# Kernel tuning notes

Hardware: AMD Instinct MI355X
Metric: run time of the kernel (lower is better)

## Reference

```python
"""One inference step of a hybrid decoder trunk (DEPTH layers) serving a prompt group and a sample group with the same weights.

Per layer (post-norm, DeepNorm residual scaling, adaLN conditioning on c):
  x <- LN(alpha*x + gate0 * 0.5*SwiGLU1(mod0(x)))                      (macaron half-step FFN)
  x <- LN(alpha*x + gate1 * W_out[ GDN_heads(u) || ShortConv_groups(u) ])  u = mod1(x), one combined W_in
  x <- LN(alpha*x + gate2 * 0.5*SwiGLU2(mod2(x)))                      (macaron half-step FFN)
with mod_i(h) = h*(1+scale_i(c)) + shift_i(c).

Inputs:
  x_prompt (BATCH, SEQ, D_MODEL), x_sample (DEC_BATCH, DEC_SEQ, D_MODEL)
  state_ssm      (DEPTH, DEC_BATCH, DN_HEADS, DN_DK, DN_DV)  gated-delta recurrent matrix
  state_conv_qkv (DEPTH, DEC_BATCH, DN_CONV-1, QKV_DIM)      last 3 pre-conv q/k/v rows
  state_conv_mix (DEPTH, DEC_BATCH, SC_CONV-1, SC_WIDTH)     last 2 rows of C*(W_in x)
  c_prompt (BATCH, D_MODEL), c_sample (DEC_BATCH, D_MODEL), then per-layer weights stacked over DEPTH.
Output tuple:
  (y_prompt (BATCH, SEQ, D_MODEL), y_sample (DEC_BATCH, DEC_SEQ, D_MODEL),
   ssm_prompt (DEPTH, BATCH, DN_HEADS, DN_DK, DN_DV), conv_qkv_prompt (DEPTH, BATCH, 3, QKV_DIM),
   conv_mix_prompt (DEPTH, BATCH, 2, SC_WIDTH),
   ssm_sample (DEPTH, DEC_BATCH, DN_HEADS, DN_DK, DN_DV), conv_qkv_sample (DEPTH, DEC_BATCH, 3, QKV_DIM),
   conv_mix_sample (DEPTH, DEC_BATCH, 2, SC_WIDTH))
"""
import math
import jax, jax.numpy as jnp
from jax import lax
import numpy as np

D_MODEL = 1024
BATCH = 8
SEQ = 2048
DEPTH = 1
DEC_BATCH = 128
DEC_SEQ = 4

MIX_WIDTH = D_MODEL
DN_HEADS = 4
DN_DK = 128
DN_DV = 128
DN_WIDTH = DN_HEADS * DN_DV
SC_WIDTH = MIX_WIDTH - DN_WIDTH
DN_CONV = 4
SC_CONV = 3
CHUNK = 64
QKV_DIM = DN_HEADS * (2 * DN_DK + DN_DV)
PROJ_DIM = QKV_DIM + 2 * DN_HEADS + DN_WIDTH + 3 * SC_WIDTH
D_FF = 2816
N_SUB = 3
ALPHA = (2 * DEPTH) ** 0.25
BETA = (8 * DEPTH) ** -0.25
LN_EPS = 1e-5
RMS_EPS = 1e-6


def layer_norm(x, g, b):
    xf = x.astype(jnp.float32)
    mu = jnp.mean(xf, -1, keepdims=True)
    var = jnp.mean(jnp.square(xf - mu), -1, keepdims=True)
    return ((xf - mu) * lax.rsqrt(var + LN_EPS) * g + b).astype(x.dtype)


def swiglu(u, wg, wu, wd):
    return (jax.nn.silu(u @ wg) * (u @ wu)) @ wd


def causal_dwconv(x, buf, w):
    W = w.shape[0]
    T = x.shape[1]
    xp = jnp.concatenate([buf.astype(x.dtype), x], axis=1)
    y = sum(xp[:, j:j + T] * w[j] for j in range(W))
    return y, xp[:, xp.shape[1] - (W - 1):]


def l2norm(x):
    xf = x.astype(jnp.float32)
    return xf * lax.rsqrt(jnp.sum(xf * xf, -1, keepdims=True) + RMS_EPS)


def gated_delta_rule(q, k, v, g, beta, s0):
    """Exact chunked gated delta rule. q,k (B,T,H,DK), v (B,T,H,DV), g (log decay), beta (B,T,H),
    s0 (B,H,DK,DV). Per token: S = exp(g) S; S += k (beta (v - k^T S))^T; o = q^T S."""
    B, T, H, _ = q.shape
    C = math.gcd(T, CHUNK)
    N = T // C
    f32 = jnp.float32

    def chunks(a):
        a = a.astype(f32).reshape((B, N, C, H) + a.shape[3:])
        return jnp.moveaxis(a, 3, 1)

    q, k, v, g, beta = chunks(q), chunks(k), chunks(v), chunks(g), chunks(beta)
    gc = jnp.cumsum(g, axis=-1)
    tril = jnp.tril(jnp.ones((C, C), bool))
    strict = jnp.tril(jnp.ones((C, C), bool), -1)
    diff = gc[..., :, None] - gc[..., None, :]
    decay = jnp.where(tril, jnp.exp(jnp.where(tril, diff, 0.0)), 0.0)
    kb = k * beta[..., None]
    L = jnp.where(strict, jnp.einsum('bhnik,bhnjk->bhnij', kb, k) * decay, 0.0)
    eye = jnp.eye(C, dtype=f32)
    Tm = lax.linalg.triangular_solve(eye + L, jnp.broadcast_to(eye, L.shape),
                                     left_side=True, lower=True)
    u = jnp.einsum('bhnij,bhnjv->bhniv', Tm, v * beta[..., None])
    w = jnp.einsum('bhnij,bhnjk->bhnik', Tm, kb * jnp.exp(gc)[..., None])
    qk = jnp.where(tril, jnp.einsum('bhnik,bhnjk->bhnij', q, k) * decay, 0.0)
    q_dec = q * jnp.exp(gc)[..., None]
    k_dec = k * jnp.exp(gc[..., -1:] - gc)[..., None]
    g_last = jnp.exp(gc[..., -1])

    def step(S, xs):
        u_n, w_n, qk_n, qd_n, kd_n, gl_n = xs
        v_new = u_n - jnp.einsum('bhck,bhkv->bhcv', w_n, S)
        o = jnp.einsum('bhck,bhkv->bhcv', qd_n, S) + jnp.einsum('bhij,bhjv->bhiv', qk_n, v_new)
        S = S * gl_n[..., None, None] + jnp.einsum('bhck,bhcv->bhkv', kd_n, v_new)
        return S, o

    xs = tuple(jnp.moveaxis(a, 2, 0) for a in (u, w, qk, q_dec, k_dec, g_last))
    S, o = lax.scan(step, s0.astype(f32), xs)
    o = jnp.transpose(o, (1, 0, 3, 2, 4)).reshape(B, T, H, -1)
    return o, S.astype(s0.dtype)


def hybrid_layer(x, c, s_ssm, s_cqkv, s_cmix, w_ada, b_ada, ln_g, ln_b,
                 f1_wg, f1_wu, f1_wd, f2_wg, f2_wu, f2_wd,
                 w_in, conv_qkv_w, a_log, dt_bias, dn_norm_g, conv_mix_w, w_out):
    B, T, D = x.shape
    mod = (jax.nn.silu(c) @ w_ada + b_ada).reshape(B, N_SUB, 3, D)
    shift, scale, gate = mod[:, :, 0], mod[:, :, 1], mod[:, :, 2]

    def modulate(h, i):
        return h * (1.0 + scale[:, None, i]) + shift[:, None, i]

    def post(h, delta, i):
        return layer_norm(ALPHA * h + gate[:, None, i] * delta, ln_g[i], ln_b[i])

    x = post(x, 0.5 * swiglu(modulate(x, 0), f1_wg, f1_wu, f1_wd), 0)

    u = modulate(x, 1)
    p = u @ w_in
    cuts = np.cumsum([QKV_DIM, DN_HEADS, DN_HEADS, DN_WIDTH, SC_WIDTH, SC_WIDTH]).tolist()
    qkv, a, b, og, sc_b, sc_c, sc_h = jnp.split(p, cuts, axis=-1)

    qkv, new_cqkv = causal_dwconv(qkv, s_cqkv, conv_qkv_w)
    qkv = jax.nn.silu(qkv)
    q, k, v = jnp.split(qkv, [DN_HEADS * DN_DK, 2 * DN_HEADS * DN_DK], axis=-1)
    q = l2norm(q.reshape(B, T, DN_HEADS, DN_DK)) * (DN_DK ** -0.5)
    k = l2norm(k.reshape(B, T, DN_HEADS, DN_DK))
    v = v.reshape(B, T, DN_HEADS, DN_DV)
    beta = jax.nn.sigmoid(b.astype(jnp.float32))
    g = -jnp.exp(a_log.astype(jnp.float32)) * jax.nn.softplus(a.astype(jnp.float32) + dt_bias)
    o, new_ssm = gated_delta_rule(q, k, v, g, beta, s_ssm)
    o = o * lax.rsqrt(jnp.mean(o * o, -1, keepdims=True) + RMS_EPS) * dn_norm_g
    o = o * jax.nn.silu(og.reshape(B, T, DN_HEADS, DN_DV).astype(jnp.float32))
    o_dn = o.reshape(B, T, DN_WIDTH).astype(x.dtype)

    z = sc_c * sc_h
    zc, new_cmix = causal_dwconv(z, s_cmix, conv_mix_w)
    o_sc = sc_b * zc

    mix = jnp.concatenate([o_dn, o_sc], axis=-1) @ w_out
    x = post(x, mix, 1)

    x = post(x, 0.5 * swiglu(modulate(x, 2), f2_wg, f2_wu, f2_wd), 2)
    return x, new_ssm, new_cqkv.astype(s_cqkv.dtype), new_cmix.astype(s_cmix.dtype)


def setup_inputs(seed: int = 0) -> dict:
    key = jax.random.key(seed)
    ks = iter(jax.random.split(key, 32))
    nrm = lambda shape, s: jax.random.normal(next(ks), shape, jnp.float32) * s
    D, L = D_MODEL, DEPTH
    return {
        "x_prompt": nrm((BATCH, SEQ, D), 1.0),
        "x_sample": nrm((DEC_BATCH, DEC_SEQ, D), 1.0),
        "state_ssm": nrm((L, DEC_BATCH, DN_HEADS, DN_DK, DN_DV), 0.1),
        "state_conv_qkv": nrm((L, DEC_BATCH, DN_CONV - 1, QKV_DIM), 1.0),
        "state_conv_mix": nrm((L, DEC_BATCH, SC_CONV - 1, SC_WIDTH), 1.0),
        "c_prompt": nrm((BATCH, D), 1.0),
        "c_sample": nrm((DEC_BATCH, D), 1.0),
        "w_ada": nrm((L, D, N_SUB * 3 * D), 0.5 * D ** -0.5),
        "b_ada": nrm((L, N_SUB * 3 * D), 0.02),
        "ln_g": 1.0 + nrm((L, N_SUB, D), 0.02),
        "ln_b": nrm((L, N_SUB, D), 0.02),
        "ffn1_wg": nrm((L, D, D_FF), D ** -0.5),
        "ffn1_wu": nrm((L, D, D_FF), D ** -0.5),
        "ffn1_wd": nrm((L, D_FF, D), BETA * D_FF ** -0.5),
        "ffn2_wg": nrm((L, D, D_FF), D ** -0.5),
        "ffn2_wu": nrm((L, D, D_FF), D ** -0.5),
        "ffn2_wd": nrm((L, D_FF, D), BETA * D_FF ** -0.5),
        "w_in": nrm((L, D, PROJ_DIM), D ** -0.5),
        "conv_qkv_w": nrm((L, DN_CONV, QKV_DIM), DN_CONV ** -0.5),
        "a_log": jnp.log(jax.random.uniform(next(ks), (L, DN_HEADS), jnp.float32, 1.0, 16.0)),
        "dt_bias": nrm((L, DN_HEADS), 0.1),
        "dn_norm_g": 1.0 + nrm((L, DN_DV), 0.02),
        "conv_mix_w": nrm((L, SC_CONV, SC_WIDTH), SC_CONV ** -0.5),
        "w_out": nrm((L, MIX_WIDTH, D), BETA * MIX_WIDTH ** -0.5),
    }


def reference(x_prompt, x_sample, state_ssm, state_conv_qkv, state_conv_mix, c_prompt, c_sample,
              w_ada, b_ada, ln_g, ln_b, ffn1_wg, ffn1_wu, ffn1_wd, ffn2_wg, ffn2_wu, ffn2_wd,
              w_in, conv_qkv_w, a_log, dt_bias, dn_norm_g, conv_mix_w, w_out):
    Bp = x_prompt.shape[0]
    dt = x_prompt.dtype
    hp, hs = x_prompt, x_sample
    sp_ssm, sp_cqkv, sp_cmix = [], [], []
    ss_ssm, ss_cqkv, ss_cmix = [], [], []
    for l in range(DEPTH):
        w = (w_ada[l], b_ada[l], ln_g[l], ln_b[l], ffn1_wg[l], ffn1_wu[l], ffn1_wd[l],
             ffn2_wg[l], ffn2_wu[l], ffn2_wd[l], w_in[l], conv_qkv_w[l], a_log[l],
             dt_bias[l], dn_norm_g[l], conv_mix_w[l], w_out[l])
        z_ssm = jnp.zeros((Bp, DN_HEADS, DN_DK, DN_DV), dt)
        z_cqkv = jnp.zeros((Bp, DN_CONV - 1, QKV_DIM), dt)
        z_cmix = jnp.zeros((Bp, SC_CONV - 1, SC_WIDTH), dt)
        hp, a1, a2, a3 = hybrid_layer(hp, c_prompt, z_ssm, z_cqkv, z_cmix, *w)
        hs, b1, b2, b3 = hybrid_layer(hs, c_sample, state_ssm[l], state_conv_qkv[l],
                                      state_conv_mix[l], *w)
        sp_ssm.append(a1); sp_cqkv.append(a2); sp_cmix.append(a3)
        ss_ssm.append(b1); ss_cqkv.append(b2); ss_cmix.append(b3)
    return (hp, hs, jnp.stack(sp_ssm), jnp.stack(sp_cqkv), jnp.stack(sp_cmix),
            jnp.stack(ss_ssm), jnp.stack(ss_cqkv), jnp.stack(ss_cmix))
```

## Files before the change

kernel.hip:

```cpp
#include <hip/hip_runtime.h>
#include <cstdio>
#include <cstdint>
namespace pg8 {
#define PG8_LAS __attribute__((address_space(3)))
typedef unsigned short bf16_t;
typedef short bf16x8 __attribute__((ext_vector_type(8)));
typedef float f32x4 __attribute__((ext_vector_type(4)));
typedef unsigned u32x4 __attribute__((ext_vector_type(4)));
constexpr int BM = 256, BK = 64, HALF = 128, HTB = HALF * BK * 2  , STAGE_BYTES = 8 * HTB, NXCD = 8, WGM = 8;

__host__ __device__ __forceinline__ int lds_byte(int r, int c) { const int st = (r >> 4) * 2 + (c >> 5), rr = r & 15, cc = c & 31, ob = rr * 64 + cc * 2; return st * 1024 + (ob ^ (((ob >> 9) & 1) << 5)); }
__host__ __device__ __forceinline__ void stage_rc(int b, int& R, int& C) { const int st = b / 1024, sb = b % 1024, swz = sb ^ (((sb >> 9) & 1) << 5); R = (st >> 1) * 16 + swz / 64; C = (st & 1) * 32 + (swz % 64) / 2; }
__host__ __device__ __forceinline__ int perm32(int rho) { const int n = rho >> 4, i = rho & 15; return 8 * (i >> 2) + 4 * n + (i & 3); }

struct Unit { int pm, pn; };
struct Gemm { const bf16_t* A; const bf16_t* Bt; int M, N, K; };

struct StaticOrder {
    int nM, nN, nwg, G, c;
    __host__ __device__ void init(int M, int N, int G_, int c_) { nM = M / BM; nN = N / BM; nwg = nM * nN; G = G_; c = c_; }
    __host__ __device__ bool next(int i, Unit& u) const {
        const long L = (long)i * G + c; if (L >= nwg) return false;
        int wgid = (int)L; { const int q = nwg / NXCD, r = nwg % NXCD, xcd = wgid % NXCD, off = wgid / NXCD; wgid = (xcd < r ? xcd * (q + 1) : r * (q + 1) + (xcd - r) * q) + off; }
        const int nig = WGM * nN, gid = wgid / nig, fm = gid * WGM, gsz = (nM - fm) < WGM ? (nM - fm) : WGM;
        u.pm = fm + ((wgid % nig) % gsz); u.pn = (wgid % nig) / gsz; return true;
    }
    __device__ __forceinline__ void a_ready(const Unit&) const {}
    __device__ __forceinline__ void done(const Unit&) const {}
};

__device__ __forceinline__ unsigned cvt_pk_bf16(float lo, float hi) { unsigned r; asm volatile("v_cvt_pk_bf16_f32 %0, %1, %2" : "=v"(r) : "v"(lo), "v"(hi)); return r; }
typedef float f32x2 __attribute__((ext_vector_type(2)));
struct EpiBf16P {
    static constexpr bool PERM = true, AFTER_DRAIN = false;
    bf16_t* O; int ldc;
    __device__ __forceinline__ void operator()(const f32x4 (&acc)[2][2][4][2], const Unit& u, int wr, int wc, int fr, int fq) const {
        const int row0 = u.pm * BM + wr * 64 + fr, col0 = u.pn * BM + wc * 32 + 8 * fq;
#pragma unroll
        for (int ai = 0; ai < 2; ++ai)
#pragma unroll
            for (int m = 0; m < 4; ++m) { bf16_t* rowp = O + (size_t)(row0 + ai * HALF + m * 16) * ldc + col0;
#pragma unroll
                for (int bj = 0; bj < 2; ++bj) { const f32x4 v0 = acc[ai][bj][m][0], v1 = acc[ai][bj][m][1];
                    u32x4 w; w.x = cvt_pk_bf16(v0[0], v0[1]); w.y = cvt_pk_bf16(v0[2], v0[3]); w.z = cvt_pk_bf16(v1[0], v1[1]); w.w = cvt_pk_bf16(v1[2], v1[3]);
                    *(u32x4*)(rowp + bj * HALF) = w; } }
    }
};
__device__ __forceinline__ float swiglu1(float g, float u) { return g * u * __builtin_amdgcn_rcpf(1.0f + __builtin_amdgcn_exp2f(-1.4426950408889634f * g)); }
struct EpiSwiglu {
    static constexpr bool PERM = true, AFTER_DRAIN = false;
    bf16_t* O; int ldc;
    __device__ __forceinline__ void operator()(const f32x4 (&acc)[2][2][4][2], const Unit& u, int wr, int wc, int fr, int fq) const {
        const int row0 = u.pm * BM + wr * 64 + fr, col0 = u.pn * HALF + wc * 32 + 8 * fq;
#pragma unroll
        for (int ai = 0; ai < 2; ++ai)
#pragma unroll
            for (int m = 0; m < 4; ++m) { bf16_t* rowp = O + (size_t)(row0 + ai * HALF + m * 16) * ldc + col0;
                const f32x4 g0 = acc[ai][0][m][0], g1 = acc[ai][0][m][1], u0 = acc[ai][1][m][0], u1 = acc[ai][1][m][1];
                u32x4 w; w.x = cvt_pk_bf16(swiglu1(g0[0], u0[0]), swiglu1(g0[1], u0[1])); w.y = cvt_pk_bf16(swiglu1(g0[2], u0[2]), swiglu1(g0[3], u0[3]));
                w.z = cvt_pk_bf16(swiglu1(g1[0], u1[0]), swiglu1(g1[1], u1[1])); w.w = cvt_pk_bf16(swiglu1(g1[2], u1[2]), swiglu1(g1[3], u1[3]));
                *(u32x4*)rowp = w; }
    }
};
template <class Epi, class Sched, bool ALIGN_EPI = false, bool SP2 = false>
__device__ __forceinline__ void gemm_phase(PG8_LAS unsigned char* lds, const Gemm g, const Sched& S, const Epi& E) {
    int tid_l = threadIdx.x; asm volatile("" : "+v"(tid_l));
    const int tid = tid_l, wid = __builtin_amdgcn_readfirstlane(tid >> 6), lane = tid & 63, wr = wid >> 2, wc = wid & 3, fr = lane & 15, fq = lane >> 4;
    const int K = g.K, nt = K / BK;
    unsigned voffA[2], voffB[2];
#pragma unroll
    for (int i = 0; i < 2; ++i) { int R, C; stage_rc(tid * 16 + i * 8192, R, C); const int Rb = Epi::PERM ? ((R & ~31) + perm32(R & 31)) : R;
        voffA[i] = (unsigned)(R * K + C) * 2u; voffB[i] = (unsigned)(Rb * K + C) * 2u; }
    const size_t kstep = (size_t)(BK * 2);
    const size_t hstep = (size_t)HALF * K * 2;
    const size_t tstep = 2 * hstep;
    const unsigned ldsw = (unsigned)wid * 1024u;
    const int aoff = lds_byte(wr * 64 + fr, fq * 8), boff = lds_byte(wc * 32 + fr, fq * 8);
#define PG8_SA(b, h) (((b) * 2 + (h)) * HTB)
#define PG8_SB(b, h) ((4 + (b) * 2 + (h)) * HTB)
#define PG8_STAGE(bufoff, gbase, voff) do { _Pragma("unroll") for (int _i = 0; _i < 2; ++_i) \
        __builtin_amdgcn_global_load_lds((const unsigned*)((const char*)(gbase) + (voff)[_i]), (PG8_LAS unsigned*)(lds + (bufoff) + ldsw + _i * 8192), 16, 0, 0); } while (0)
#define PG8_LDA(dst, b, h) do { _Pragma("unroll") for (int m = 0; m < 4; ++m) _Pragma("unroll") for (int k = 0; k < 2; ++k) dst[m][k] = *(const PG8_LAS bf16x8*)(lds + PG8_SA(b, h) + aoff + m * 2048 + k * 1024); } while (0)
#define PG8_LDB(dst, b, h) do { _Pragma("unroll") for (int n = 0; n < 2; ++n) _Pragma("unroll") for (int k = 0; k < 2; ++k) dst[n][k] = *(const PG8_LAS bf16x8*)(lds + PG8_SB(b, h) + boff + n * 2048 + k * 1024); } while (0)
#define PG8_MMA(ai, bj, At, Bt) do { __builtin_amdgcn_s_setprio(1); _Pragma("unroll") for (int m = 0; m < 4; ++m) _Pragma("unroll") for (int n = 0; n < 2; ++n) _Pragma("unroll") for (int k = 0; k < 2; ++k) \
        acc[ai][bj][m][n] = __builtin_amdgcn_mfma_f32_16x16x32_bf16(Bt[n][k], At[m][k], acc[ai][bj][m][n], 0, 0, 0); __builtin_amdgcn_s_setprio(0); } while (0)
#define PG8_WAIT_V(n) asm volatile("s_waitcnt vmcnt(" #n ")" ::: "memory")
#define PG8_WAIT_L(n) asm volatile("s_waitcnt lgkmcnt(" #n ")" ::: "memory")
#define PG8_BAR __builtin_amdgcn_s_barrier()
#define PG8_SCHED __builtin_amdgcn_sched_barrier(0)
    Unit cur, nxt; int ui = 0;
    if (!S.next(0, cur)) return;
    f32x4 acc[2][2][4][2];
#pragma unroll
    for (int a = 0; a < 2; ++a)
#pragma unroll
        for (int b = 0; b < 2; ++b)
#pragma unroll
            for (int m = 0; m < 4; ++m)
#pragma unroll
                for (int n = 0; n < 2; ++n) acc[a][b][m][n] = (f32x4){0.f, 0.f, 0.f, 0.f};
    bf16x8 At[4][2], B0[2][2], B1[2][2];
    const char* cA = (const char*)g.A + (size_t)cur.pm * tstep; const char* cB = (const char*)g.Bt + (size_t)cur.pn * tstep;
    S.a_ready(cur);
    if constexpr (SP2) {
        PG8_STAGE(PG8_SB(0, 0), cB, voffB); PG8_STAGE(PG8_SB(0, 1), cB + hstep, voffB); PG8_STAGE(PG8_SA(0, 0), cA, voffA); PG8_STAGE(PG8_SA(0, 1), cA + hstep, voffA);
        if (wr == 1) PG8_BAR;
        PG8_WAIT_V(2); PG8_BAR;
        PG8_STAGE(PG8_SB(1, 0), cB + kstep, voffB); PG8_STAGE(PG8_SA(1, 0), cA + kstep, voffA); PG8_STAGE(PG8_SB(1, 1), cB + hstep + kstep, voffB);
        PG8_WAIT_V(6); PG8_BAR;
    } else {
        PG8_STAGE(PG8_SB(0, 0), cB, voffB); PG8_STAGE(PG8_SA(0, 0), cA, voffA); PG8_STAGE(PG8_SB(0, 1), cB + hstep, voffB); PG8_STAGE(PG8_SA(0, 1), cA + hstep, voffA);
        if (wr == 1) PG8_BAR;
        PG8_WAIT_V(4); PG8_BAR;
        PG8_STAGE(PG8_SB(1, 0), cB + kstep, voffB); PG8_STAGE(PG8_SA(1, 0), cA + kstep, voffA); PG8_STAGE(PG8_SB(1, 1), cB + hstep + kstep, voffB);
        PG8_WAIT_V(6); PG8_BAR;
    }
    for (;;) {
        const bool has_next = S.next(ui + 1, nxt);
        const char* nA = has_next ? (const char*)g.A + (size_t)nxt.pm * tstep : cA; const char* nB = has_next ? (const char*)g.Bt + (size_t)nxt.pn * tstep : cB;
        for (int t = 0; t < nt; t += 2) {
            const bool last = (t == nt - 2);
            const char* a1 = cA + (size_t)(t + 1) * kstep;
            const char* a2 = last ? nA : cA + (size_t)(t + 2) * kstep; const char* b2 = last ? nB : cB + (size_t)(t + 2) * kstep;
            const char* a3 = a2 + kstep; const char* b3 = b2 + kstep;
            if (last && has_next) S.a_ready(nxt);
            if constexpr (SP2) {
            PG8_LDB(B0, 0, 0); PG8_LDB(B1, 0, 1); PG8_SCHED; PG8_LDA(At, 0, 0); PG8_STAGE(PG8_SA(1, 1), a1 + hstep, voffA);
            PG8_WAIT_V(8); PG8_WAIT_L(0); PG8_BAR; PG8_MMA(0, 0, At, B0); PG8_MMA(0, 1, At, B1); PG8_BAR; PG8_SCHED;
            PG8_LDA(At, 0, 1); PG8_STAGE(PG8_SB(0, 0), b2, voffB); PG8_STAGE(PG8_SB(0, 1), b2 + hstep, voffB); PG8_STAGE(PG8_SA(0, 0), a2, voffA);
            PG8_WAIT_V(8); PG8_WAIT_L(0); PG8_BAR; PG8_MMA(1, 0, At, B0); PG8_MMA(1, 1, At, B1); PG8_BAR; PG8_SCHED;
            PG8_LDB(B0, 1, 0); PG8_LDB(B1, 1, 1); PG8_SCHED; PG8_LDA(At, 1, 0); PG8_STAGE(PG8_SA(0, 1), a2 + hstep, voffA);
            PG8_WAIT_V(8); PG8_WAIT_L(0); PG8_BAR; PG8_MMA(0, 0, At, B0); PG8_MMA(0, 1, At, B1); PG8_BAR; PG8_SCHED;
            PG8_LDA(At, 1, 1); PG8_STAGE(PG8_SB(1, 0), b3, voffB); PG8_STAGE(PG8_SB(1, 1), b3 + hstep, voffB); PG8_STAGE(PG8_SA(1, 0), a3, voffA);
            PG8_WAIT_V(8); PG8_WAIT_L(0); PG8_BAR; PG8_MMA(1, 0, At, B0); PG8_MMA(1, 1, At, B1); PG8_BAR; PG8_SCHED;
            } else {
            PG8_LDB(B0, 0, 0); PG8_SCHED; PG8_LDA(At, 0, 0); PG8_STAGE(PG8_SA(1, 1), a1 + hstep, voffA);
            PG8_WAIT_L(8); PG8_BAR; PG8_WAIT_L(0); PG8_MMA(0, 0, At, B0); PG8_BAR; PG8_SCHED;
            PG8_LDB(B1, 0, 1); PG8_STAGE(PG8_SB(0, 0), b2, voffB);
            PG8_BAR; PG8_WAIT_L(0); PG8_MMA(0, 1, At, B1); PG8_BAR;
            PG8_LDA(At, 0, 1); PG8_STAGE(PG8_SA(0, 0), a2, voffA);
            PG8_BAR; PG8_WAIT_L(0); PG8_MMA(1, 0, At, B0); PG8_BAR; PG8_SCHED;
            PG8_STAGE(PG8_SB(0, 1), b2 + hstep, voffB);
            PG8_WAIT_V(6); PG8_BAR; PG8_MMA(1, 1, At, B1); PG8_BAR;
            PG8_LDB(B0, 1, 0); PG8_SCHED; PG8_LDA(At, 1, 0); PG8_STAGE(PG8_SA(0, 1), a2 + hstep, voffA);
            PG8_WAIT_L(8); PG8_BAR; PG8_WAIT_L(0); PG8_MMA(0, 0, At, B0); PG8_BAR; PG8_SCHED;
            PG8_LDB(B1, 1, 1); PG8_STAGE(PG8_SB(1, 0), b3, voffB);
            PG8_BAR; PG8_WAIT_L(0); PG8_MMA(0, 1, At, B1); PG8_BAR;
            PG8_LDA(At, 1, 1); PG8_STAGE(PG8_SA(1, 0), a3, voffA);
            PG8_BAR; PG8_WAIT_L(0); PG8_MMA(1, 0, At, B0); PG8_BAR; PG8_SCHED;
            PG8_STAGE(PG8_SB(1, 1), b3 + hstep, voffB);
            PG8_WAIT_V(6); PG8_BAR; PG8_MMA(1, 1, At, B1); PG8_BAR;
            }
        }
        if constexpr (ALIGN_EPI) { if (wr == 0) PG8_BAR; }
        if constexpr (!Epi::AFTER_DRAIN) { E(acc, cur, wr, wc, fr, fq); S.done(cur); }
        if (!has_next) break;
#pragma unroll
        for (int a = 0; a < 2; ++a)
#pragma unroll
            for (int b = 0; b < 2; ++b)
#pragma unroll
                for (int m = 0; m < 4; ++m)
#pragma unroll
                    for (int n = 0; n < 2; ++n) acc[a][b][m][n] = (f32x4){0.f, 0.f, 0.f, 0.f};
        cur = nxt; cA = nA; cB = nB; ++ui;
        if constexpr (ALIGN_EPI) { if (wr == 1) PG8_BAR; }
    }
    PG8_WAIT_V(0);
    if constexpr (!ALIGN_EPI) { if (wr == 0) PG8_BAR; }
    PG8_BAR;
    if constexpr (Epi::AFTER_DRAIN) { E.fused(acc, cur, wr, wc, fr, fq, lds, wid, lane); S.done(cur); }
#undef PG8_SA
#undef PG8_SB
#undef PG8_STAGE
#undef PG8_LDA
#undef PG8_LDB
#undef PG8_MMA
#undef PG8_WAIT_V
#undef PG8_WAIT_L
#undef PG8_BAR
#undef PG8_SCHED
}
}
constexpr int NWAVES = 8;
constexpr int D = 1024, NB = 8, T = 2048, NS = 128, TS = 4, FF = 2816, PROJ = 3592, QKV = 1536, NH = 4;
constexpr int MP = NB * T, MS = NS * TS, M = MP + MS, NSEQ = NB + NS;
constexpr int NUP = 2 * FF, NIN = 3584, MODW = 9 * D;
constexpr float ALPHA = 1.189207115002721f, LN_EPS = 1e-5f;
constexpr size_t O_Y = 0, O_SSM_P = (size_t)M * D, O_CQ_P = O_SSM_P + (size_t)NB * NH * 128 * 128, O_CM_P = O_CQ_P + (size_t)NB * 3 * QKV,
                 O_SSM_S = O_CM_P + (size_t)NB * 2 * 512, O_CQ_S = O_SSM_S + (size_t)NS * NH * 128 * 128, O_CM_S = O_CQ_S + (size_t)NS * 3 * QKV,
                 O_END = O_CM_S + (size_t)NS * 2 * 512;
constexpr size_t MiB = 1u << 20, KiB = 1u << 10;
constexpr size_t WS_CTL = 0, CTL_ZERO_BYTES = 1 * MiB;
constexpr size_t WS_MOD = 1 * MiB;
constexpr size_t WS_W1U = 6 * MiB, WS_W1D = 17 * MiB, WS_W2U = 22 * MiB + 512 * KiB, WS_W2D = 33 * MiB + 512 * KiB, WS_WIN = 39 * MiB, WS_WOUT = 46 * MiB;
constexpr size_t WS_GB = 48 * MiB;
constexpr size_t WS_XM = 49 * MiB, WS_Y = 82 * MiB, WS_HP = 115 * MiB, WS_END = 256 * MiB;
static_assert(WS_MOD + (size_t)NSEQ * MODW * 4 <= WS_W1U && WS_W1U + (size_t)NUP * D * 2 <= WS_W1D && WS_W1D + (size_t)D * FF * 2 <= WS_W2U && WS_W2U + (size_t)NUP * D * 2 <= WS_W2D &&
              WS_W2D + (size_t)D * FF * 2 <= WS_WIN && WS_WIN + (size_t)NIN * D * 2 <= WS_WOUT && WS_WOUT + (size_t)D * D * 2 <= WS_GB && WS_GB + (size_t)M * 8 * 4 <= WS_XM &&
              WS_XM + (size_t)M * D * 2 <= WS_Y && WS_Y + (size_t)M * D * 2 <= WS_HP && WS_HP + (size_t)M * NIN * 2 <= WS_END, "d_ws map");
constexpr int CW_TMO = 0, CW_CODE = 1, CW_BAR = 4096;
constexpr int RING_OFF = 0, RING_BYTES = 131072, LDSCTL_OFF = RING_BYTES, MISC_OFF = LDSCTL_OFF + 320, LDS_BYTES = 147456;

#define GAS __attribute__((address_space(1)))
#define LAS __attribute__((address_space(3)))
typedef unsigned short bf16;
typedef unsigned v4u __attribute__((ext_vector_type(4)));
typedef unsigned v2u __attribute__((ext_vector_type(2)));
typedef float f32x4 __attribute__((ext_vector_type(4)));
typedef short bf16x8 __attribute__((ext_vector_type(8)));
typedef GAS unsigned gu32;
#define RLX_AGENT __ATOMIC_RELAXED, __HIP_MEMORY_SCOPE_AGENT
#define LDS_WAIT() asm volatile("s_waitcnt lgkmcnt(0)" ::: "memory")
#define VM_WAIT() asm volatile("s_waitcnt vmcnt(0)" ::: "memory")
__device__ __forceinline__ unsigned f2bf(float f) { unsigned u = __builtin_bit_cast(unsigned, f); return (u + 0x7fffu + ((u >> 16) & 1u)) >> 16; }
typedef float f32x2_t __attribute__((ext_vector_type(2))); typedef __bf16 bf16x2_t __attribute__((ext_vector_type(2)));
__device__ __forceinline__ unsigned pk2(float lo, float hi) { const f32x2_t v = {lo, hi}; const bf16x2_t b = __builtin_convertvector(v, bf16x2_t); return __builtin_bit_cast(unsigned, b); }
__device__ __forceinline__ float bf_lo(unsigned w) { return __builtin_bit_cast(float, w << 16); }
__device__ __forceinline__ float bf_hi(unsigned w) { return __builtin_bit_cast(float, w & 0xffff0000u); }
__device__ __forceinline__ float silu_f(float x) { return x * __builtin_amdgcn_rcpf(1.0f + __builtin_amdgcn_exp2f(-1.4426950408889634f * x)); }

#define XB_TMO      128
#define XB_XCNT(j)  (256  + 64 * (j))
#define XB_XSUB(j)  (1280 + 64 * (j))
#define XB_XGEN(j)  (2304 + 64 * (j))
#define XB_TOP      3328
#define XB_TOPGEN   3392
#define XCD_BAR_WORDS 3456
#define XB_SPIN_CAP (1u << 18)
__device__ __forceinline__ unsigned xb_ld(unsigned* p)              { return __hip_atomic_load(p, __ATOMIC_RELAXED, __HIP_MEMORY_SCOPE_AGENT); }
__device__ __forceinline__ unsigned xb_add(unsigned* p, unsigned v) { return __hip_atomic_fetch_add(p, v, __ATOMIC_RELAXED, __HIP_MEMORY_SCOPE_AGENT); }
__device__ __forceinline__ unsigned xb_xcc_id() { return (unsigned)__builtin_amdgcn_s_getreg((3 << 11) | 20) & 0xFu; }
#define XB_SPIN(cond, bar) do { unsigned _sp = 0; while (cond) { __builtin_amdgcn_s_sleep(1); \
    if ((++_sp & 255u) == 0u) { if (xb_ld(&(bar)[XB_TMO])) break; if (_sp > XB_SPIN_CAP) { atomicAdd(&(bar)[XB_TMO], 1u); break; } } } } while (0)
struct XcdBarrier { unsigned* bar; unsigned x; volatile LAS unsigned* st; };
__device__ __forceinline__ XcdBarrier xcd_barrier_post(unsigned* bar, volatile LAS unsigned* st) {
    XcdBarrier b; b.bar = bar; b.x = xb_xcc_id(); b.st = st;
    if (threadIdx.x == 0) (void)xb_add(&bar[XB_XCNT(b.x)], 1u);
    return b;
}
__device__ __forceinline__ void xcd_barrier_complete(unsigned* bar, unsigned x, unsigned& nloc, unsigned& nx) {
    const unsigned G = gridDim.x * gridDim.y * gridDim.z;
    unsigned sum, cnt, mine, sp = 0u;
    for (;;) {
        sum = 0u; cnt = 0u; mine = 0u;
#pragma unroll
        for (unsigned j = 0; j < 16; ++j) { const unsigned c = xb_ld(&bar[XB_XCNT(j)]); sum += c; cnt += (c > 0u) ? 1u : 0u; mine = (j == x) ? c : mine; }
        if (sum == G) break;
        __builtin_amdgcn_s_sleep(1);
        if ((++sp & 255u) == 0u) { if (xb_ld(&bar[XB_TMO])) break; if (sp > XB_SPIN_CAP) { atomicAdd(&bar[XB_TMO], 1u); break; } }
    }
    nloc = mine > 0u ? mine : 1u; nx = cnt > 0u ? cnt : 1u;
}
__device__ __forceinline__ void xcd_barrier(const XcdBarrier& b) {
    asm volatile("s_waitcnt vmcnt(0)" ::: "memory");
    __syncthreads();
    if (threadIdx.x == 0) {
        unsigned* bar = b.bar;
        __builtin_amdgcn_s_waitcnt(0);
        unsigned nloc = b.st[0], nx = b.st[1];
        if (nloc == 0u) { xcd_barrier_complete(bar, b.x, nloc, nx); b.st[0] = nloc; b.st[1] = nx; }
        const unsigned old = xb_add(&bar[XB_XSUB(b.x)], 1u);
        const unsigned gen = old / nloc;
        if (old + 1u == (gen + 1u) * nloc) {
            __builtin_amdgcn_fence(__ATOMIC_RELEASE, "agent");
            asm volatile("s_waitcnt vmcnt(0)" ::: "memory");
            const unsigned og = xb_add(&bar[XB_TOP], 1u);
            const unsigned tg = og / nx;
            if (og + 1u == (tg + 1u) * nx) xb_add(&bar[XB_TOPGEN], 1u);
            else XB_SPIN(xb_ld(&bar[XB_TOPGEN]) == tg, bar);
            __builtin_amdgcn_fence(__ATOMIC_ACQUIRE, "agent");
            xb_add(&bar[XB_XGEN(b.x)], 1u);
            asm volatile("s_waitcnt vmcnt(0)" ::: "memory");
        } else {
            XB_SPIN(xb_ld(&bar[XB_XGEN(b.x)]) == gen, bar);
            __builtin_amdgcn_fence(__ATOMIC_ACQUIRE, "agent");
            asm volatile("s_waitcnt vmcnt(0)" ::: "memory");
        }
    }
    __syncthreads();
}

struct Frame {
    LAS unsigned char* lds;
    volatile LAS unsigned* MISC;
    gu32* ctl;
    int tid, lane, wave, vcu, G;
    const float *in_0, *in_1, *in_2, *in_3, *in_4, *in_5, *in_6, *in_7, *in_8, *in_9, *in_10, *in_11, *in_12, *in_13, *in_14, *in_15, *in_16, *in_17, *in_18, *in_19, *in_20, *in_21, *in_22, *in_23; float* out; unsigned char* ws;
};
__device__ __forceinline__ float wave_sum(float v) {
#pragma unroll
    for (int o = 1; o < 64; o <<= 1) v += __shfl_xor(v, o);
    return v;
}
__device__ __forceinline__ int seq_of(int m) { return m < MP ? (m >> 11) : NB + ((m - MP) >> 2); }

__device__ __forceinline__ void p0_ada(Frame& F) {
    constexpr int RS = 528;
    const int unit = F.wave * F.G + (int)blockIdx.x;
    const bool has = unit < 576;
    const int n0 = unit * 16, m = F.lane & 15, g = F.lane >> 4;
    const float* wada = F.in_7;
    f32x4 acc[9];
#pragma unroll
    for (int i = 0; i < 9; ++i) acc[i] = (f32x4){0.f, 0.f, 0.f, 0.f};
    for (int kc = 0; kc < 4; ++kc) {
        float af[8][8];
        if (has) {
#pragma unroll
            for (int ks = 0; ks < 8; ++ks)
#pragma unroll
                for (int j = 0; j < 8; ++j) af[ks][j] = wada[(size_t)(kc * 256 + ks * 32 + 8 * g + j) * MODW + n0 + m];
        }
#pragma unroll
        for (int i = 0; i < 9; ++i) {
            const int gi = F.tid + 512 * i, row = gi >> 5, kg = gi & 31;
            v4u o = (v4u){0u, 0u, 0u, 0u};
            if (row < NSEQ) {
                const float* c = (row < NB ? F.in_5 + (size_t)row * D : F.in_6 + (size_t)(row - NB) * D) + kc * 256 + kg * 8;
                const f32x4 a = *(const f32x4*)c, b = *(const f32x4*)(c + 4);
                o.x = pk2(silu_f(a.x), silu_f(a.y)); o.y = pk2(silu_f(a.z), silu_f(a.w)); o.z = pk2(silu_f(b.x), silu_f(b.y)); o.w = pk2(silu_f(b.z), silu_f(b.w));
            }
            *(LAS v4u*)(F.lds + row * RS + kg * 16) = o;
        }
        LDS_WAIT(); __syncthreads();
        if (has) {
#pragma unroll
            for (int ks = 0; ks < 8; ++ks) {
                v4u aw; aw.x = pk2(af[ks][0], af[ks][1]); aw.y = pk2(af[ks][2], af[ks][3]); aw.z = pk2(af[ks][4], af[ks][5]); aw.w = pk2(af[ks][6], af[ks][7]);
                const bf16x8 A = __builtin_bit_cast(bf16x8, aw);
#pragma unroll
                for (int nt = 0; nt < 9; ++nt) {
                    const bf16x8 B = *(const LAS bf16x8*)(F.lds + (16 * nt + m) * RS + (ks * 32 + 8 * g) * 2);
                    acc[nt] = __builtin_amdgcn_mfma_f32_16x16x32_bf16(A, B, acc[nt], 0, 0, 0);
                }
            }
        }
        LDS_WAIT(); __syncthreads();
    }
    if (has) {
        const f32x4 bv = *(const f32x4*)(F.in_8 + n0 + 4 * g);
        float* mod = (float*)(F.ws + WS_MOD);
#pragma unroll
        for (int nt = 0; nt < 9; ++nt) { const int s = 16 * nt + m; if (s < NSEQ) *(f32x4*)(mod + (size_t)s * MODW + n0 + 4 * g) = acc[nt] + bv; }
    }
}
__device__ __forceinline__ void transpose_item(const float* W, int ldw, int src_col0, bf16* WT, int K, int dst_row0, int kb, LAS float* scr, int lane) {
    const int k0 = 64 * kb;
#pragma unroll 8
    for (int i = 0; i < 32; ++i) { const int kk = 2 * i + (lane >> 5); scr[kk * 33 + (lane & 31)] = W[(size_t)(k0 + kk) * ldw + src_col0 + (lane & 31)]; }
    LDS_WAIT(); asm volatile("" ::: "memory");
    const int c = lane & 7;
#pragma unroll
    for (int j = 0; j < 4; ++j) { const int n = (lane >> 3) + 8 * j; const LAS float* s = scr + (8 * c) * 33 + n;
        v4u o; o.x = pk2(s[0 * 33], s[1 * 33]); o.y = pk2(s[2 * 33], s[3 * 33]); o.z = pk2(s[4 * 33], s[5 * 33]); o.w = pk2(s[6 * 33], s[7 * 33]);
        *(GAS v4u*)(WT + (size_t)(dst_row0 + n) * K + k0 + 8 * c) = o; }
    LDS_WAIT(); asm volatile("" ::: "memory");
}
__device__ __forceinline__ void p0_convert(Frame& F) {
    LAS float* scr = (LAS float*)(F.lds + RING_OFF + F.wave * 16384);
    const int gw = F.vcu * NWAVES + F.wave, NGW = F.G * NWAVES;
    constexpr int I_U = 16 * 88, I_D = 44 * 32, I_IN = 16 * 112, I_O = 16 * 32;
    constexpr int NITEMS = 4 * I_U + 2 * I_D + I_IN + I_O;
    for (int it = gw; it < NITEMS; it += NGW) {
        int r = it;
        if (r < 4 * I_U) { const int w = r / I_U; r -= w * I_U; const int kb = r / 88, nb = r % 88;
            transpose_item(w == 0 ? F.in_11 : w == 1 ? F.in_12 : w == 2 ? F.in_14 : F.in_15, FF, 32 * nb, (bf16*)(F.ws + (w < 2 ? WS_W1U : WS_W2U)), D, 256 * (nb >> 2) + 32 * (nb & 3) + 128 * (w & 1), kb, scr, F.lane); continue; }
        r -= 4 * I_U;
        if (r < 2 * I_D) { const int w = r / I_D; r -= w * I_D; const int kb = r / 32, nb = r % 32;
            transpose_item(w == 0 ? F.in_13 : F.in_16, D, 32 * nb, (bf16*)(F.ws + (w == 0 ? WS_W1D : WS_W2D)), FF, 32 * nb, kb, scr, F.lane); continue; }
        r -= 2 * I_D;
        if (r < I_IN) { const int kb = r / 112, nb = r % 112;
            transpose_item(F.in_17, PROJ, nb < 48 ? 32 * nb : 1544 + 32 * (nb - 48), (bf16*)(F.ws + WS_WIN), D, nb < 48 ? 32 * nb : 1536 + 32 * (nb - 48), kb, scr, F.lane); continue; }
        r -= I_IN;
        { const int kb = r / 32, nb = r % 32; transpose_item(F.in_23, D, 32 * nb, (bf16*)(F.ws + WS_WOUT), D, 32 * nb, kb, scr, F.lane); }
    }
}
__device__ __forceinline__ void p1_mod(Frame& F) {
    const int gw = F.vcu * NWAVES + F.wave, NGW = F.G * NWAVES;
    const float* mod = (const float*)(F.ws + WS_MOD); bf16* XM = (bf16*)(F.ws + WS_XM);
    for (int m = gw; m < M; m += NGW) {
        const float* xr = m < MP ? F.in_0 + (size_t)m * D : F.in_1 + (size_t)(m - MP) * D;
        const float* ms = mod + (size_t)seq_of(m) * MODW;
#pragma unroll
        for (int j = 0; j < 4; ++j) { const int d = 4 * F.lane + 256 * j;
            const f32x4 v = *(const f32x4*)(xr + d), sh = *(const f32x4*)(ms + d), sc = *(const f32x4*)(ms + D + d);
            const f32x4 o = v * (sc + 1.0f) + sh; v2u w; w.x = pk2(o.x, o.y); w.y = pk2(o.z, o.w);
            *(GAS v2u*)(XM + (size_t)m * D + d) = w; }
    }
}
template <int I>
__device__ __forceinline__ void ln_pass(Frame& F, float yscale) {
    const int gw = F.vcu * NWAVES + F.wave, NGW = F.G * NWAVES;
    const float* mod = (const float*)(F.ws + WS_MOD); bf16* XM = (bf16*)(F.ws + WS_XM); const bf16* Y = (const bf16*)(F.ws + WS_Y);
    const float* lg = F.in_9 + I * D; const float* lb = F.in_10 + I * D;
    LAS float* W8 = (LAS float*)(F.lds + RING_OFF);
    if (I == 0) {
        for (int e = F.tid; e < 8 * D; e += NWAVES * 64) { const int d = e >> 3, j = e & 7; W8[j * D + d] = F.in_17[(size_t)d * PROJ + QKV + j]; }
        LDS_WAIT(); __syncthreads();
    }
    for (int m = gw; m < M; m += NGW) {
        const float* xr = (I == 0) ? (m < MP ? F.in_0 + (size_t)m * D : F.in_1 + (size_t)(m - MP) * D) : F.out + (size_t)m * D;
        const float* ms = mod + (size_t)seq_of(m) * MODW + I * 3 * D;
        f32x4 v[4]; float s = 0.f;
#pragma unroll
        for (int j = 0; j < 4; ++j) { const int d = 4 * F.lane + 256 * j;
            const f32x4 x = *(const f32x4*)(xr + d), gt = *(const f32x4*)(ms + 2 * D + d); const v2u yw = *(const GAS v2u*)(Y + (size_t)m * D + d);
            const f32x4 y = (f32x4){bf_lo(yw.x), bf_hi(yw.x), bf_lo(yw.y), bf_hi(yw.y)};
            v[j] = x * ALPHA + gt * y * yscale; s += (v[j].x + v[j].y) + (v[j].z + v[j].w); }
        const float mean = wave_sum(s) * (1.f / D); float s2 = 0.f;
#pragma unroll
        for (int j = 0; j < 4; ++j) { v[j] = v[j] - mean; s2 += (v[j].x * v[j].x + v[j].y * v[j].y) + (v[j].z * v[j].z + v[j].w * v[j].w); }
        const float rstd = 1.f / sqrtf(wave_sum(s2) * (1.f / D) + LN_EPS);
        float ab[8];
#pragma unroll
        for (int q = 0; q < 8; ++q) ab[q] = 0.f;
#pragma unroll
        for (int j = 0; j < 4; ++j) { const int d = 4 * F.lane + 256 * j;
            const f32x4 o = v[j] * rstd * *(const f32x4*)(lg + d) + *(const f32x4*)(lb + d);
            *(f32x4*)(F.out + (size_t)m * D + d) = o;
            if (I < 2) { const f32x4 sh = *(const f32x4*)(ms + 3 * D + d), sc = *(const f32x4*)(ms + 4 * D + d);
                const f32x4 u = o * (sc + 1.0f) + sh; v2u w; w.x = pk2(u.x, u.y); w.y = pk2(u.z, u.w);
                *(GAS v2u*)(XM + (size_t)m * D + d) = w;
                if (I == 0) {
#pragma unroll
                    for (int q = 0; q < 8; ++q) { const f32x4 wv = *(const LAS f32x4*)(W8 + q * D + d); ab[q] += (u.x * wv.x + u.y * wv.y) + (u.z * wv.z + u.w * wv.w); } } }
        }
        if (I == 0) {
#pragma unroll
            for (int q = 0; q < 8; ++q) ab[q] = wave_sum(ab[q]);
            if (F.lane < 4) { const int h = F.lane; float a = h == 0 ? ab[0] : h == 1 ? ab[1] : h == 2 ? ab[2] : ab[3], b = h == 0 ? ab[4] : h == 1 ? ab[5] : h == 2 ? ab[6] : ab[7];
                const float z = a + F.in_20[h]; const float sp = z > 20.f ? z : log1pf(__expf(z));
                float* GB = (float*)(F.ws + WS_GB);
                GB[(size_t)m * 4 + h] = -__expf(F.in_19[h]) * sp;
                GB[(size_t)M * 4 + (size_t)m * 4 + h] = 1.f / (1.f + __expf(-b)); }
        }
    }
    if (I == 0) { LDS_WAIT(); __syncthreads(); }
}
constexpr int PC_OG = 1536, PC_SB = 2048, PC_SC = 2560, PC_SH = 3072;
constexpr size_t FRB_AW = WS_Y, FRB_AQD = WS_Y + 16 * MiB;
constexpr size_t FRB_AQK = WS_HP + (size_t)M * NIN * 2, FRB_GL = FRB_AQK + 8 * MiB;
static_assert(FRB_AQD + 16 * MiB <= WS_HP && FRB_GL + 4096 <= WS_END, "fragment map");
__device__ __forceinline__ unsigned char* fr_akd(const Frame& F) { return (unsigned char*)(F.out + O_SSM_S); }
__device__ __forceinline__ unsigned char* fr_u(const Frame& F) { return (unsigned char*)(F.out + O_SSM_S) + 16 * MiB; }

__device__ __forceinline__ void unpack8(const v4u w, float (&f)[8]) {
    f[0] = bf_lo(w.x); f[1] = bf_hi(w.x); f[2] = bf_lo(w.y); f[3] = bf_hi(w.y); f[4] = bf_lo(w.z); f[5] = bf_hi(w.z); f[6] = bf_lo(w.w); f[7] = bf_hi(w.w);
}
__device__ __forceinline__ void d1_unit(Frame& F, int ci) {
    constexpr int RAW = 0, RAWS = 768, KBI = 0, KHI = 17408, QHI = 34816, IMS = 272, VB = 52224, KG = 84992, SC = 117760, CW = 118784;
    constexpr int LM = 0, QKI = 17408, QKS = 136, WIM = 34816;
    const int bh = ci >> 5, n = ci & 31, b = bh >> 2, h = bh & 3, row0 = b * T + 64 * n;
    int tid_l = F.tid; asm volatile("" : "+v"(tid_l));
    const int tid = tid_l, lane = tid & 63, wave = F.wave;
    LAS unsigned char* L = F.lds;
    LAS float* SCf = (LAS float*)(L + SC);
    LAS float* CWf = (LAS float*)(L + CW);
    const bf16* P = (const bf16*)(F.ws + WS_HP);
    const float* GB = (const float*)(F.ws + WS_GB);
    for (int p = tid; p < 67 * 48; p += 512) { const int r = p / 48, q = p % 48, part = q >> 4, c8 = q & 15, tok = r - 3;
        v4u val = (v4u){0u, 0u, 0u, 0u};
        if (n > 0 || tok >= 0) val = *(const GAS v4u*)(P + (size_t)(row0 + tok) * NIN + part * 512 + h * 128 + c8 * 8);
        *(LAS v4u*)(L + RAW + r * RAWS + q * 16) = val; }
    for (int e = tid; e < 1536; e += 512) { const int i = e / 384, q = e % 384; CWf[e] = F.in_18[i * QKV + (q >> 7) * 512 + h * 128 + (q & 127)]; }
    if (wave == 0) {
        const float gv = GB[(size_t)(row0 + lane) * 4 + h], bt = GB[(size_t)M * 4 + (size_t)(row0 + lane) * 4 + h];
        float gc = gv;
#pragma unroll
        for (int o = 1; o < 64; o <<= 1) { const float t = __shfl_up(gc, o); if (lane >= o) gc += t; }
        const float glast = __shfl(gc, 63);
        SCf[lane] = gc; SCf[64 + lane] = bt; SCf[128 + lane] = __expf(gc); SCf[192 + lane] = __expf(glast - gc);
        if (lane == 0) ((float*)(F.ws + FRB_GL))[ci] = __expf(glast);
    }
    LDS_WAIT(); __syncthreads();
    const int tok = tid >> 3, sub = tid & 7;
    float val[6][8];
#pragma unroll
    for (int i = 0; i < 6; ++i) { const int cg = (i >> 1) * 16 + (i & 1) * 8 + sub;
        float a[8];
#pragma unroll
        for (int e = 0; e < 8; ++e) a[e] = 0.f;
#pragma unroll
        for (int tap = 0; tap < 4; ++tap) { float x[8]; unpack8(*(const LAS v4u*)(L + RAW + (tok + tap) * RAWS + cg * 16), x);
            const f32x4 w0 = *(const LAS f32x4*)(CWf + tap * 384 + cg * 8), w1 = *(const LAS f32x4*)(CWf + tap * 384 + cg * 8 + 4);
            a[0] += x[0] * w0.x; a[1] += x[1] * w0.y; a[2] += x[2] * w0.z; a[3] += x[3] * w0.w; a[4] += x[4] * w1.x; a[5] += x[5] * w1.y; a[6] += x[6] * w1.z; a[7] += x[7] * w1.w; }
#pragma unroll
        for (int e = 0; e < 8; ++e) val[i][e] = silu_f(a[e]); }
    float sq = 0.f, sk = 0.f;
#pragma unroll
    for (int e = 0; e < 8; ++e) { sq += val[0][e] * val[0][e] + val[1][e] * val[1][e]; sk += val[2][e] * val[2][e] + val[3][e] * val[3][e]; }
#pragma unroll
    for (int o = 1; o < 8; o <<= 1) { sq += __shfl_xor(sq, o); sk += __shfl_xor(sk, o); }
    const float rq = rsqrtf(sq + 1e-6f) * 0.08838834764831845f, rk = rsqrtf(sk + 1e-6f);
    const float bt = SCf[64 + tok], egt = SCf[128 + tok];
    LDS_WAIT(); __syncthreads();
    unsigned char* AQD = F.ws + FRB_AQD + (size_t)ci * 16384;
#pragma unroll
    for (int i = 0; i < 2; ++i) { const int dk0 = (i * 8 + sub) * 8;
        float q[8];
#pragma unroll
        for (int e = 0; e < 8; ++e) q[e] = val[i][e] * rq;
        v4u w; w.x = pk2(q[0], q[1]); w.y = pk2(q[2], q[3]); w.z = pk2(q[4], q[5]); w.w = pk2(q[6], q[7]);
        *(LAS v4u*)(L + QHI + tok * IMS + dk0 * 2) = w;
        const int s = dk0 >> 5, jh = (dk0 >> 4) & 1, g2 = (dk0 >> 3) & 1, mt = tok >> 4, m = tok & 15;
#pragma unroll
        for (int half = 0; half < 2; ++half) { const int g = 2 * g2 + half;
            v2u o; o.x = pk2(q[4 * half] * egt, q[4 * half + 1] * egt); o.y = pk2(q[4 * half + 2] * egt, q[4 * half + 3] * egt);
            *(GAS v2u*)(AQD + ((size_t)((mt * 4 + s) * 64 + m + 16 * g) * 8 + 4 * jh) * 2) = o; } }
#pragma unroll
    for (int i = 0; i < 2; ++i) { const int dk0 = (i * 8 + sub) * 8;
        float k[8];
#pragma unroll
        for (int e = 0; e < 8; ++e) k[e] = val[2 + i][e] * rk;
        v4u w; w.x = pk2(k[0], k[1]); w.y = pk2(k[2], k[3]); w.z = pk2(k[4], k[5]); w.w = pk2(k[6], k[7]);
        *(LAS v4u*)(L + KHI + tok * IMS + dk0 * 2) = w;
        v4u wb; wb.x = pk2(k[0] * bt, k[1] * bt); wb.y = pk2(k[2] * bt, k[3] * bt); wb.z = pk2(k[4] * bt, k[5] * bt); wb.w = pk2(k[6] * bt, k[7] * bt);
        *(LAS v4u*)(L + KBI + tok * IMS + dk0 * 2) = wb;
        const float f = bt * egt;
        *(LAS f32x4*)(L + KG + tok * 512 + dk0 * 4) = (f32x4){k[0] * f, k[1] * f, k[2] * f, k[3] * f};
        *(LAS f32x4*)(L + KG + tok * 512 + dk0 * 4 + 16) = (f32x4){k[4] * f, k[5] * f, k[6] * f, k[7] * f}; }
#pragma unroll
    for (int i = 0; i < 2; ++i) { const int dv0 = (i * 8 + sub) * 8;
        *(LAS f32x4*)(L + VB + tok * 512 + dv0 * 4) = (f32x4){val[4 + i][0] * bt, val[4 + i][1] * bt, val[4 + i][2] * bt, val[4 + i][3] * bt};
        *(LAS f32x4*)(L + VB + tok * 512 + dv0 * 4 + 16) = (f32x4){val[4 + i][4] * bt, val[4 + i][5] * bt, val[4 + i][6] * bt, val[4 + i][7] * bt}; }
    LDS_WAIT(); __syncthreads();
    const int kind = wave >> 2, ti = wave & 3, m16 = lane & 15, g4 = lane >> 4;
    f32x4 acc[4];
#pragma unroll
    for (int tj = 0; tj < 4; ++tj) acc[tj] = (f32x4){0.f, 0.f, 0.f, 0.f};
#pragma unroll
    for (int s = 0; s < 4; ++s) {
        const bf16x8 A = *(const LAS bf16x8*)(L + (kind == 0 ? KBI : QHI) + (16 * ti + m16) * IMS + (32 * s + 8 * g4) * 2);
#pragma unroll
        for (int tj = 0; tj < 4; ++tj) if (tj <= ti) {
            const bf16x8 B = *(const LAS bf16x8*)(L + KHI + (16 * tj + m16) * IMS + (32 * s + 8 * g4) * 2);
            acc[tj] = __builtin_amdgcn_mfma_f32_16x16x32_bf16(A, B, acc[tj], 0, 0, 0); }
    }
    {
        unsigned char* AKD = fr_akd(F) + (size_t)ci * 16384;
#pragma unroll
        for (int rep = 0; rep < 2; ++rep) { const int lf = tid + 512 * rep, frag = lf >> 6, ln = lf & 63, Tt = frag >> 1, s2 = frag & 1, m = ln & 15, g = ln >> 4;
            float kd[8];
#pragma unroll
            for (int j = 0; j < 8; ++j) { const int tk = 32 * s2 + 16 * (j >> 2) + 4 * g + (j & 3);
                const unsigned short hv = *(const LAS unsigned short*)(L + KHI + tk * IMS + (16 * Tt + m) * 2);
                kd[j] = __builtin_bit_cast(float, (unsigned)hv << 16) * SCf[192 + tk]; }
            v4u o; o.x = pk2(kd[0], kd[1]); o.y = pk2(kd[2], kd[3]); o.z = pk2(kd[4], kd[5]); o.w = pk2(kd[6], kd[7]);
            *(GAS v4u*)(AKD + (size_t)lf * 16) = o; }
    }
    LDS_WAIT(); __syncthreads();
#pragma unroll
    for (int tj = 0; tj < 4; ++tj)
#pragma unroll
        for (int r = 0; r < 4; ++r) { const int i = 16 * ti + 4 * g4 + r, j = 16 * tj + m16;
            const float dec = (tj <= ti && i >= j) ? __expf(SCf[i] - SCf[j]) : 0.f;
            const float v = (tj <= ti) ? acc[tj][r] * dec : 0.f;
            if (kind == 0) { if (tj <= ti) *(LAS float*)(L + LM + i * 256 + j * 4) = (i > j) ? v : 0.f; }
            else *(LAS unsigned short*)(L + QKI + i * QKS + j * 2) = (unsigned short)f2bf(v); }
    LDS_WAIT(); __syncthreads();
    if (wave < 4) {
        const int c = tid;
        const LAS unsigned char* rhsp = L + (c < 128 ? VB : KG) + (c & 127) * 4;
        float x[64];
#pragma unroll
        for (int i = 0; i < 64; ++i) {
            float sum = *(const LAS float*)(rhsp + i * 512);
#pragma unroll
            for (int j4 = 0; j4 < (i + 3) / 4; ++j4) { const f32x4 l = *(const LAS f32x4*)(L + LM + i * 256 + j4 * 16);
                if (4 * j4 + 0 < i) sum -= l.x * x[4 * j4 + 0];
                if (4 * j4 + 1 < i) sum -= l.y * x[4 * j4 + 1];
                if (4 * j4 + 2 < i) sum -= l.z * x[4 * j4 + 2];
                if (4 * j4 + 3 < i) sum -= l.w * x[4 * j4 + 3]; }
            x[i] = sum;
        }
        if (c < 128) {
            unsigned char* U = fr_u(F) + (size_t)ci * 16384 + (size_t)(c >> 4) * 2048;
#pragma unroll
            for (int mt = 0; mt < 4; ++mt)
#pragma unroll
                for (int g = 0; g < 4; ++g) { const int t0 = 16 * mt + 4 * g; v2u o; o.x = pk2(x[t0], x[t0 + 1]); o.y = pk2(x[t0 + 2], x[t0 + 3]);
                    *(GAS v2u*)(U + (size_t)(mt * 64 + (c & 15) + 16 * g) * 8) = o; }
        } else {
            const int dk = c - 128;
#pragma unroll
            for (int i = 0; i < 64; ++i) *(LAS unsigned short*)(L + WIM + i * IMS + dk * 2) = (unsigned short)f2bf(x[i]);
        }
    } else {
        unsigned char* AQK = F.ws + FRB_AQK + (size_t)ci * 8192;
#pragma unroll
        for (int rep = 0; rep < 2; ++rep) { const int lf = (tid - 256) + 256 * rep, frag = lf >> 6, ln = lf & 63, mt = frag >> 1, s2 = frag & 1, m = ln & 15, g = ln >> 4;
            const v2u a = *(const LAS v2u*)(L + QKI + (16 * mt + m) * QKS + (32 * s2 + 4 * g) * 2);
            const v2u bq = *(const LAS v2u*)(L + QKI + (16 * mt + m) * QKS + (32 * s2 + 16 + 4 * g) * 2);
            *(GAS v4u*)(AQK + (size_t)lf * 16) = (v4u){a.x, a.y, bq.x, bq.y}; }
    }
    LDS_WAIT(); __syncthreads();
    {
        unsigned char* AW = F.ws + FRB_AW + (size_t)ci * 16384;
#pragma unroll
        for (int rep = 0; rep < 2; ++rep) { const int lf = tid + 512 * rep, frag = lf >> 6, ln = lf & 63, mt = frag >> 2, s = frag & 3, m = ln & 15, g = ln >> 4;
            const v2u a = *(const LAS v2u*)(L + WIM + (16 * mt + m) * IMS + (32 * s + 4 * g) * 2);
            const v2u bq = *(const LAS v2u*)(L + WIM + (16 * mt + m) * IMS + (32 * s + 16 + 4 * g) * 2);
            *(GAS v4u*)(AW + (size_t)lf * 16) = (v4u){a.x, a.y, bq.x, bq.y}; }
    }
    LDS_WAIT(); __syncthreads();
}
__device__ __forceinline__ void scan_phase(Frame& F) {
    if (F.wave != 0) return;
    constexpr int BUFB = 59392;
    const int unit = (int)blockIdx.x, bh = unit >> 3, sl = unit & 7, b = bh >> 2, h = bh & 3, lane = F.lane, dvl = lane & 15, g = lane >> 4;
    LAS unsigned char* L = F.lds;
    const unsigned char* gAW = F.ws + FRB_AW + (size_t)bh * 32 * 16384 + lane * 16;
    const unsigned char* gAQD = F.ws + FRB_AQD + (size_t)bh * 32 * 16384 + lane * 16;
    const unsigned char* gAKD = fr_akd(F) + (size_t)bh * 32 * 16384 + lane * 16;
    const unsigned char* gAQK = F.ws + FRB_AQK + (size_t)bh * 32 * 8192 + lane * 16;
    const unsigned char* gU = fr_u(F) + (size_t)bh * 32 * 16384 + (size_t)sl * 2048 + lane * 16;
    const float* GL = (const float*)(F.ws + FRB_GL) + bh * 32;
    bf16* MIX = (bf16*)(F.ws + WS_XM);
#define SCAN_ISSUE(n_, buf_) do { LAS unsigned char* B_ = L + (buf_) * BUFB; \
        _Pragma("unroll") for (int f_ = 0; f_ < 16; ++f_) __builtin_amdgcn_global_load_lds((const unsigned*)(gAW + (size_t)(n_) * 16384 + f_ * 1024), (LAS unsigned*)(B_ + f_ * 1024), 16, 0, 0); \
        _Pragma("unroll") for (int f_ = 0; f_ < 16; ++f_) __builtin_amdgcn_global_load_lds((const unsigned*)(gAQD + (size_t)(n_) * 16384 + f_ * 1024), (LAS unsigned*)(B_ + 16384 + f_ * 1024), 16, 0, 0); \
        _Pragma("unroll") for (int f_ = 0; f_ < 16; ++f_) __builtin_amdgcn_global_load_lds((const unsigned*)(gAKD + (size_t)(n_) * 16384 + f_ * 1024), (LAS unsigned*)(B_ + 32768 + f_ * 1024), 16, 0, 0); \
        _Pragma("unroll") for (int f_ = 0; f_ < 8; ++f_) __builtin_amdgcn_global_load_lds((const unsigned*)(gAQK + (size_t)(n_) * 8192 + f_ * 1024), (LAS unsigned*)(B_ + 49152 + f_ * 1024), 16, 0, 0); \
        _Pragma("unroll") for (int f_ = 0; f_ < 2; ++f_) __builtin_amdgcn_global_load_lds((const unsigned*)(gU + (size_t)(n_) * 16384 + f_ * 1024), (LAS unsigned*)(B_ + 57344 + f_ * 1024), 16, 0, 0); } while (0)
    f32x4 St[8];
#pragma unroll
    for (int t = 0; t < 8; ++t) St[t] = (f32x4){0.f, 0.f, 0.f, 0.f};
    SCAN_ISSUE(0, 0);
    float gl_next = __hip_atomic_load(GL, __ATOMIC_RELAXED, __HIP_MEMORY_SCOPE_AGENT);
    for (int n = 0; n < 32; ++n) {
        asm volatile("s_waitcnt vmcnt(0)" ::: "memory");
        asm volatile("" : "+v"(gl_next));
        const float gl = gl_next;
        if (n + 1 < 32) { SCAN_ISSUE(n + 1, (n + 1) & 1); gl_next = __hip_atomic_load(GL + n + 1, __ATOMIC_RELAXED, __HIP_MEMORY_SCOPE_AGENT); }
        const LAS unsigned char* B = L + (n & 1) * BUFB + lane * 16;
        bf16x8 Bs[4];
#pragma unroll
        for (int s = 0; s < 4; ++s) { v4u w; w.x = pk2(St[2 * s][0], St[2 * s][1]); w.y = pk2(St[2 * s][2], St[2 * s][3]); w.z = pk2(St[2 * s + 1][0], St[2 * s + 1][1]); w.w = pk2(St[2 * s + 1][2], St[2 * s + 1][3]);
            Bs[s] = __builtin_bit_cast(bf16x8, w); }
        f32x4 accA[4], accO[4];
#pragma unroll
        for (int mt = 0; mt < 4; ++mt) { accA[mt] = (f32x4){0.f, 0.f, 0.f, 0.f}; accO[mt] = (f32x4){0.f, 0.f, 0.f, 0.f}; }
#pragma unroll
        for (int mt = 0; mt < 4; ++mt)
#pragma unroll
            for (int s = 0; s < 4; ++s) accA[mt] = __builtin_amdgcn_mfma_f32_16x16x32_bf16(*(const LAS bf16x8*)(B + (mt * 4 + s) * 1024), Bs[s], accA[mt], 0, 0, 0);
#pragma unroll
        for (int mt = 0; mt < 4; ++mt)
#pragma unroll
            for (int s = 0; s < 4; ++s) accO[mt] = __builtin_amdgcn_mfma_f32_16x16x32_bf16(*(const LAS bf16x8*)(B + 16384 + (mt * 4 + s) * 1024), Bs[s], accO[mt], 0, 0, 0);
        f32x4 vn[4];
#pragma unroll
        for (int mt = 0; mt < 4; ++mt) { const v2u uw = *(const LAS v2u*)(L + (n & 1) * BUFB + 57344 + (mt * 64 + lane) * 8);
            vn[mt] = (f32x4){bf_lo(uw.x), bf_hi(uw.x), bf_lo(uw.y), bf_hi(uw.y)} - accA[mt]; }
        bf16x8 Bv[2];
#pragma unroll
        for (int s2 = 0; s2 < 2; ++s2) { v4u w; w.x = pk2(vn[2 * s2][0], vn[2 * s2][1]); w.y = pk2(vn[2 * s2][2], vn[2 * s2][3]); w.z = pk2(vn[2 * s2 + 1][0], vn[2 * s2 + 1][1]); w.w = pk2(vn[2 * s2 + 1][2], vn[2 * s2 + 1][3]);
            Bv[s2] = __builtin_bit_cast(bf16x8, w); }
#pragma unroll
        for (int mt = 0; mt < 4; ++mt)
#pragma unroll
            for (int s2 = 0; s2 < 2; ++s2) accO[mt] = __builtin_amdgcn_mfma_f32_16x16x32_bf16(*(const LAS bf16x8*)(B + 49152 + (mt * 2 + s2) * 1024), Bv[s2], accO[mt], 0, 0, 0);
#pragma unroll
        for (int mt = 0; mt < 4; ++mt)
#pragma unroll
            for (int r = 0; r < 4; ++r) MIX[(size_t)(b * T + 64 * n + 16 * mt + 4 * g + r) * D + h * 128 + 16 * sl + dvl] = (bf16)f2bf(accO[mt][r]);
#pragma unroll
        for (int t = 0; t < 8; ++t) { St[t] = St[t] * gl;
#pragma unroll
            for (int s2 = 0; s2 < 2; ++s2) St[t] = __builtin_amdgcn_mfma_f32_16x16x32_bf16(*(const LAS bf16x8*)(B + 32768 + (t * 2 + s2) * 1024), Bv[s2], St[t], 0, 0, 0); }
    }
#undef SCAN_ISSUE
    float* So = F.out + O_SSM_P + (size_t)bh * 128 * 128;
#pragma unroll
    for (int t = 0; t < 8; ++t)
#pragma unroll
        for (int r = 0; r < 4; ++r) So[(size_t)(16 * t + 4 * g + r) * 128 + 16 * sl + dvl] = St[t][r];
}
__device__ __forceinline__ void p8_rows(Frame& F) {
    const int gw = F.vcu * NWAVES + F.wave, NGW = F.G * NWAVES, lane = F.lane;
    bf16* MIX = (bf16*)(F.ws + WS_XM); const bf16* P = (const bf16*)(F.ws + WS_HP);
    for (int m = gw; m < M; m += NGW) {
        const bool prm = m < MP; const int t = prm ? (m & (T - 1)) : ((m - MP) & 3), sq = prm ? (m >> 11) : ((m - MP) >> 2);
        if (prm) {
            float o[8], og[8]; unpack8(*(const GAS v4u*)(MIX + (size_t)m * D + lane * 8), o); unpack8(*(const GAS v4u*)(P + (size_t)m * NIN + PC_OG + lane * 8), og);
            float ss = 0.f;
#pragma unroll
            for (int e = 0; e < 8; ++e) ss += o[e] * o[e];
#pragma unroll
            for (int of = 1; of < 16; of <<= 1) ss += __shfl_xor(ss, of);
            const float rn = rsqrtf(ss * (1.f / 128.f) + 1e-6f);
            const f32x4 g0 = *(const f32x4*)(F.in_21 + (lane & 15) * 8), g1 = *(const f32x4*)(F.in_21 + (lane & 15) * 8 + 4);
            const float gg[8] = {g0.x, g0.y, g0.z, g0.w, g1.x, g1.y, g1.z, g1.w};
            float r[8];
#pragma unroll
            for (int e = 0; e < 8; ++e) r[e] = o[e] * rn * gg[e] * silu_f(og[e]);
            *(GAS v4u*)(MIX + (size_t)m * D + lane * 8) = (v4u){pk2(r[0], r[1]), pk2(r[2], r[3]), pk2(r[4], r[5]), pk2(r[6], r[7])};
        }
        float zc[8], z2[8];
#pragma unroll
        for (int e = 0; e < 8; ++e) zc[e] = 0.f;
#pragma unroll
        for (int i = 0; i < 3; ++i) { const int tt = t - 2 + i; float z[8];
            if (tt >= 0) { float c[8], hh[8]; unpack8(*(const GAS v4u*)(P + (size_t)(m - 2 + i) * NIN + PC_SC + lane * 8), c); unpack8(*(const GAS v4u*)(P + (size_t)(m - 2 + i) * NIN + PC_SH + lane * 8), hh);
#pragma unroll
                for (int e = 0; e < 8; ++e) z[e] = c[e] * hh[e]; }
            else if (!prm) { const float* sb = F.in_4 + ((size_t)sq * 2 + (2 + tt)) * 512 + lane * 8; const f32x4 a = *(const f32x4*)sb, bq = *(const f32x4*)(sb + 4);
                z[0] = a.x; z[1] = a.y; z[2] = a.z; z[3] = a.w; z[4] = bq.x; z[5] = bq.y; z[6] = bq.z; z[7] = bq.w; }
            else {
#pragma unroll
                for (int e = 0; e < 8; ++e) z[e] = 0.f; }
            const f32x4 w0 = *(const f32x4*)(F.in_22 + i * 512 + lane * 8), w1 = *(const f32x4*)(F.in_22 + i * 512 + lane * 8 + 4);
            zc[0] += z[0] * w0.x; zc[1] += z[1] * w0.y; zc[2] += z[2] * w0.z; zc[3] += z[3] * w0.w; zc[4] += z[4] * w1.x; zc[5] += z[5] * w1.y; zc[6] += z[6] * w1.z; zc[7] += z[7] * w1.w;
            if (i == 2) {
#pragma unroll
                for (int e = 0; e < 8; ++e) z2[e] = z[e]; }
        }
        float sb[8]; unpack8(*(const GAS v4u*)(P + (size_t)m * NIN + PC_SB + lane * 8), sb);
        *(GAS v4u*)(MIX + (size_t)m * D + 512 + lane * 8) = (v4u){pk2(sb[0] * zc[0], sb[1] * zc[1]), pk2(sb[2] * zc[2], sb[3] * zc[3]), pk2(sb[4] * zc[4], sb[5] * zc[5]), pk2(sb[6] * zc[6], sb[7] * zc[7])};
        const int Tg = prm ? T : TS;
        if (t >= Tg - 2) { float* cm = F.out + (prm ? O_CM_P : O_CM_S) + ((size_t)(prm ? sq : sq) * 2 + (t - (Tg - 2))) * 512 + lane * 8;
            *(f32x4*)cm = (f32x4){z2[0], z2[1], z2[2], z2[3]}; *(f32x4*)(cm + 4) = (f32x4){z2[4], z2[5], z2[6], z2[7]}; }
        if (t >= Tg - 3) { float* cq = F.out + (prm ? O_CQ_P : O_CQ_S) + ((size_t)sq * 3 + (t - (Tg - 3))) * QKV;
#pragma unroll
            for (int j = 0; j < 3; ++j) { float q[8]; unpack8(*(const GAS v4u*)(P + (size_t)m * NIN + j * 512 + lane * 8), q);
                *(f32x4*)(cq + j * 512 + lane * 8) = (f32x4){q[0], q[1], q[2], q[3]}; *(f32x4*)(cq + j * 512 + lane * 8 + 4) = (f32x4){q[4], q[5], q[6], q[7]}; } }
    }
}
__device__ __forceinline__ void p8_sample_unit(Frame& F, int unit) {
    int tid_l = F.tid; asm volatile("" : "+v"(tid_l));
    const int sq = unit >> 2, h = unit & 3, tid = tid_l, lane = tid & 63, wave = F.wave;
    LAS float* Lf = (LAS float*)F.lds;
    LAS float* QKV_ = Lf;
    LAS float* RED = Lf + 1536;
    LAS float* SCAL = Lf + 2048;
    LAS float* OB = Lf + 2080;
    const bf16* P = (const bf16*)(F.ws + WS_HP); const float* GB = (const float*)(F.ws + WS_GB);
    const int m0 = MP + 4 * sq;
    if (tid < 384) { const int part = tid >> 7, ch = tid & 127, c = part * 512 + h * 128 + ch;
        float xp[7];
#pragma unroll
        for (int i = 0; i < 3; ++i) xp[i] = F.in_3[((size_t)sq * 3 + i) * QKV + c];
#pragma unroll
        for (int t = 0; t < 4; ++t) xp[3 + t] = __builtin_bit_cast(float, (unsigned)P[(size_t)(m0 + t) * NIN + c] << 16);
        const float w0 = F.in_18[c], w1 = F.in_18[QKV + c], w2 = F.in_18[2 * QKV + c], w3 = F.in_18[3 * QKV + c];
#pragma unroll
        for (int t = 0; t < 4; ++t) QKV_[(part * 4 + t) * 128 + ch] = silu_f(xp[t] * w0 + xp[t + 1] * w1 + xp[t + 2] * w2 + xp[t + 3] * w3); }
    LDS_WAIT(); __syncthreads();
    {
        const int part = wave >> 2, t = wave & 3; const float a = QKV_[(part * 4 + t) * 128 + lane], bq = QKV_[(part * 4 + t) * 128 + 64 + lane];
        const float ss = wave_sum(a * a + bq * bq); const float rn = rsqrtf(ss + 1e-6f) * (part == 0 ? 0.08838834764831845f : 1.0f);
        QKV_[(part * 4 + t) * 128 + lane] = a * rn; QKV_[(part * 4 + t) * 128 + 64 + lane] = bq * rn; }
    LDS_WAIT(); __syncthreads();
    const int kq = tid >> 7, dv = tid & 127;
    float S[32];
    const float* S0 = F.in_2 + ((size_t)(sq * 4 + h) * 128 + 32 * kq) * 128 + dv;
#pragma unroll
    for (int i = 0; i < 32; ++i) S[i] = S0[(size_t)i * 128];
#pragma unroll 1
    for (int t = 0; t < 4; ++t) {
        const float dec = __expf(GB[(size_t)(m0 + t) * 4 + h]), bt = GB[(size_t)M * 4 + (size_t)(m0 + t) * 4 + h];
        const LAS float* qv = QKV_ + (0 * 4 + t) * 128 + 32 * kq; const LAS float* kv = QKV_ + (1 * 4 + t) * 128 + 32 * kq;
        float ks = 0.f;
#pragma unroll
        for (int i = 0; i < 32; ++i) { S[i] *= dec; ks += kv[i] * S[i]; }
        RED[kq * 128 + dv] = ks;
        LDS_WAIT(); __syncthreads();
        const float kS = (RED[dv] + RED[128 + dv]) + (RED[256 + dv] + RED[384 + dv]);
        const float vn = bt * (QKV_[(2 * 4 + t) * 128 + dv] - kS);
        float o = 0.f;
#pragma unroll
        for (int i = 0; i < 32; ++i) { S[i] += kv[i] * vn; o += qv[i] * S[i]; }
        LDS_WAIT(); __syncthreads();
        RED[kq * 128 + dv] = o;
        LDS_WAIT(); __syncthreads();
        if (kq == 0) OB[t * 128 + dv] = (RED[dv] + RED[128 + dv]) + (RED[256 + dv] + RED[384 + dv]);
        LDS_WAIT(); __syncthreads();
    }
    float* So = F.out + O_SSM_S + ((size_t)(sq * 4 + h) * 128 + 32 * kq) * 128 + dv;
#pragma unroll
    for (int i = 0; i < 32; ++i) So[(size_t)i * 128] = S[i];
    if (wave < 4) { const int t = wave; const float a = OB[t * 128 + lane], bq = OB[t * 128 + 64 + lane];
        const float rn = rsqrtf(wave_sum(a * a + bq * bq) * (1.f / 128.f) + 1e-6f);
        bf16* MIX = (bf16*)(F.ws + WS_XM);
        const float og0 = __builtin_bit_cast(float, (unsigned)P[(size_t)(m0 + t) * NIN + PC_OG + h * 128 + lane] << 16), og1 = __builtin_bit_cast(float, (unsigned)P[(size_t)(m0 + t) * NIN + PC_OG + h * 128 + 64 + lane] << 16);
        MIX[(size_t)(m0 + t) * D + h * 128 + lane] = (bf16)f2bf(a * rn * F.in_21[lane] * silu_f(og0));
        MIX[(size_t)(m0 + t) * D + h * 128 + 64 + lane] = (bf16)f2bf(bq * rn * F.in_21[64 + lane] * silu_f(og1)); }
    LDS_WAIT(); __syncthreads();
}
struct Args { const float* in[24]; float* out; unsigned char* ws; int ph_lo, ph_hi; };
constexpr int N_PHASES = 14;
__global__ void __launch_bounds__(NWAVES * 64, 2) mk_fwd(Args args) {
    extern __shared__ __attribute__((aligned(16))) unsigned char lds[];
    Frame F;
    F.lds = (LAS unsigned char*)lds;
    F.MISC = (volatile LAS unsigned*)(F.lds + MISC_OFF);
    F.tid = threadIdx.x; F.lane = F.tid & 63; F.wave = __builtin_amdgcn_readfirstlane(F.tid >> 6);
    F.G = gridDim.x; { const int bx = blockIdx.x; F.vcu = (F.G % 8 == 0) ? (bx % 8) * (F.G / 8) + bx / 8 : bx; }
    F.in_0 = args.in[0]; F.in_1 = args.in[1]; F.in_2 = args.in[2]; F.in_3 = args.in[3]; F.in_4 = args.in[4]; F.in_5 = args.in[5]; F.in_6 = args.in[6]; F.in_7 = args.in[7]; F.in_8 = args.in[8]; F.in_9 = args.in[9]; F.in_10 = args.in[10]; F.in_11 = args.in[11];
    F.in_12 = args.in[12]; F.in_13 = args.in[13]; F.in_14 = args.in[14]; F.in_15 = args.in[15]; F.in_16 = args.in[16]; F.in_17 = args.in[17]; F.in_18 = args.in[18]; F.in_19 = args.in[19]; F.in_20 = args.in[20]; F.in_21 = args.in[21]; F.in_22 = args.in[22]; F.in_23 = args.in[23];
    F.out = args.out; F.ws = args.ws;
    F.ctl = (gu32*)(F.ws + WS_CTL);
    for (int u = F.tid; u < (LDS_BYTES - LDSCTL_OFF) / 4; u += NWAVES * 64) ((LAS unsigned*)(F.lds + LDSCTL_OFF))[u] = 0u;
    __syncthreads();
    XcdBarrier bar = xcd_barrier_post((unsigned*)(F.ctl + CW_BAR), F.MISC + 8);
    const int lo = args.ph_lo, hi = args.ph_hi;
#ifndef PHASE_MASK
#define PHASE_MASK 0xFFFFF
#endif
#define IN(k) (((PHASE_MASK >> (k)) & 1) && lo <= (k) && (k) < hi)
#define FRESH() do { int t_ = threadIdx.x; asm volatile("" : "+v"(t_)); F.tid = t_; F.lane = t_ & 63; } while (0)
#define SEAM(k) do { if (IN(k) && IN((k) + 1)) xcd_barrier(bar); } while (0)
    bf16* const XM = (bf16*)(F.ws + WS_XM); bf16* const Yb = (bf16*)(F.ws + WS_Y); bf16* const HB = (bf16*)(F.ws + WS_HP);

    if (IN(0)) { FRESH(); p0_ada(F); p0_convert(F); } SEAM(0);
    if (IN(1)) { FRESH(); p1_mod(F); } SEAM(1);
    if (IN(2)) { FRESH();
        pg8::Gemm g{XM, (const bf16*)(F.ws + WS_W1U), M, NUP, D}; pg8::StaticOrder S; S.init(M, NUP, F.G, (int)blockIdx.x);
        pg8::EpiSwiglu E{HB, FF};
        pg8::gemm_phase<pg8::EpiSwiglu, pg8::StaticOrder, true, true>(F.lds + RING_OFF, g, S, E);
    } SEAM(2);
    if (IN(3)) { FRESH();
        pg8::Gemm g{HB, (const bf16*)(F.ws + WS_W1D), M, D, FF}; pg8::StaticOrder S; S.init(M, D, F.G, (int)blockIdx.x);
        pg8::EpiBf16P E{Yb, D};
        pg8::gemm_phase<pg8::EpiBf16P, pg8::StaticOrder, true, true>(F.lds + RING_OFF, g, S, E);
    } SEAM(3);
    if (IN(4)) { FRESH(); ln_pass<0>(F, 0.5f); } SEAM(4);
    if (IN(5)) { FRESH();
        pg8::Gemm g{XM, (const bf16*)(F.ws + WS_WIN), M, NIN, D}; pg8::StaticOrder S; S.init(M, NIN, F.G, (int)blockIdx.x);
        pg8::EpiBf16P E{HB, NIN};
        pg8::gemm_phase<pg8::EpiBf16P, pg8::StaticOrder, true, true>(F.lds + RING_OFF, g, S, E);
    } SEAM(5);
    if (IN(6)) { FRESH(); for (int ci = (int)blockIdx.x; ci < 1024; ci += F.G) d1_unit(F, ci); } SEAM(6);
    if (IN(7)) { FRESH(); scan_phase(F); } SEAM(7);
    if (IN(8)) { FRESH(); p8_rows(F); for (int u = (int)blockIdx.x; u < 4 * NS; u += F.G) p8_sample_unit(F, u); } SEAM(8);
    if (IN(9)) { FRESH();
        pg8::Gemm g{XM, (const bf16*)(F.ws + WS_WOUT), M, D, D}; pg8::StaticOrder S; S.init(M, D, F.G, (int)blockIdx.x);
        pg8::EpiBf16P E{Yb, D};
        pg8::gemm_phase<pg8::EpiBf16P, pg8::StaticOrder, true, true>(F.lds + RING_OFF, g, S, E);
    } SEAM(9);
    if (IN(10)) { FRESH(); ln_pass<1>(F, 1.0f); } SEAM(10);
    if (IN(11)) { FRESH();
        pg8::Gemm g{XM, (const bf16*)(F.ws + WS_W2U), M, NUP, D}; pg8::StaticOrder S; S.init(M, NUP, F.G, (int)blockIdx.x);
        pg8::EpiSwiglu E{HB, FF};
        pg8::gemm_phase<pg8::EpiSwiglu, pg8::StaticOrder, true, true>(F.lds + RING_OFF, g, S, E);
    } SEAM(11);
    if (IN(12)) { FRESH();
        pg8::Gemm g{HB, (const bf16*)(F.ws + WS_W2D), M, D, FF}; pg8::StaticOrder S; S.init(M, D, F.G, (int)blockIdx.x);
        pg8::EpiBf16P E{Yb, D};
        pg8::gemm_phase<pg8::EpiBf16P, pg8::StaticOrder, true, true>(F.lds + RING_OFF, g, S, E);
    } SEAM(12);
    if (IN(13)) { FRESH(); ln_pass<2>(F, 0.5f); }
#undef IN
#undef SEAM
}
extern "C" void kernel_launch(void* const* d_in, const int* in_sizes, int n_in, void* d_out, int out_size, void* d_ws, size_t ws_size, hipStream_t stream) {
    static int ok = 0;
    if (ok == 0) {
        int dev = 0, cus = 0;
        if (n_in != 24 || out_size != (int)O_END || ws_size < WS_END || hipGetDevice(&dev) != hipSuccess || hipDeviceGetAttribute(&cus, hipDeviceAttributeMultiprocessorCount, dev) != hipSuccess || cus < 256 ||
            hipFuncSetAttribute((const void*)mk_fwd, hipFuncAttributeMaxDynamicSharedMemorySize, LDS_BYTES) != hipSuccess) {
            fprintf(stderr, "kernel_launch: unexpected problem/device (n_in %d out %d ws %zu cus %d); nothing launched\n", n_in, out_size, ws_size, cus); ok = -1; return; }
        ok = 1;
    }
    if (ok < 0) return;
    (void)hipMemsetAsync((char*)d_ws + WS_CTL, 0, CTL_ZERO_BYTES, stream);
    Args a{};
    for (int i = 0; i < 24; ++i) a.in[i] = (const float*)d_in[i];
    a.out = (float*)d_out; a.ws = (unsigned char*)d_ws; a.ph_lo = 0; a.ph_hi = N_PHASES;
    hipLaunchKernelGGL(mk_fwd, dim3(256), dim3(NWAVES * 64), LDS_BYTES, stream, a);
}
```

Measured before the change: 1.232 ms.

## Split sample-group GEMMs, restructure LN, W_in epilogue layout and scan phases

Routes the small sample-group rows (4 tokens per sequence) through a dedicated split-K MFMA GEMM instead of padding them into the 256-row tile GEMM for the down and output projections. LayerNorm is restructured to process 8 prompt rows per wave with prefetch and hoisted parameter loads. The W_in epilogue now splits its output into two separately strided buffers. The scan and d3 phases are reorganised, the weight conversion is split into two templated passes, and the barrier census moves to kernel start. Debug and probe macros for per-phase repetition and ablation are added, all off by default.

```diff
diff --git a/kernel.hip b/kernel.hip
--- a/kernel.hip
+++ b/kernel.hip
@@ -33,13 +33,15 @@
 typedef float f32x2 __attribute__((ext_vector_type(2)));
 struct EpiBf16P {
     static constexpr bool PERM = true, AFTER_DRAIN = false;
-    bf16_t* O; int ldc;
+    bf16_t* O; int ldc; int split_pn; bf16_t* O2; int ldc2;
     __device__ __forceinline__ void operator()(const f32x4 (&acc)[2][2][4][2], const Unit& u, int wr, int wc, int fr, int fq) const {
-        const int row0 = u.pm * BM + wr * 64 + fr, col0 = u.pn * BM + wc * 32 + 8 * fq;
+        const bool second = split_pn > 0 && u.pn >= split_pn;
+        bf16_t* const base = second ? O2 : O; const int ld = second ? ldc2 : ldc;
+        const int row0 = u.pm * BM + wr * 64 + fr, col0 = (second ? u.pn - split_pn : u.pn) * BM + wc * 32 + 8 * fq;
 #pragma unroll
         for (int ai = 0; ai < 2; ++ai)
 #pragma unroll
-            for (int m = 0; m < 4; ++m) { bf16_t* rowp = O + (size_t)(row0 + ai * HALF + m * 16) * ldc + col0;
+            for (int m = 0; m < 4; ++m) { bf16_t* rowp = base + (size_t)(row0 + ai * HALF + m * 16) * ld + col0;
 #pragma unroll
                 for (int bj = 0; bj < 2; ++bj) { const f32x4 v0 = acc[ai][bj][m][0], v1 = acc[ai][bj][m][1];
                     u32x4 w; w.x = cvt_pk_bf16(v0[0], v0[1]); w.y = cvt_pk_bf16(v0[2], v0[3]); w.z = cvt_pk_bf16(v1[0], v1[1]); w.w = cvt_pk_bf16(v1[2], v1[3]);
@@ -252,6 +254,10 @@
     }
     nloc = mine > 0u ? mine : 1u; nx = cnt > 0u ? cnt : 1u;
 }
+__device__ __forceinline__ void xcd_barrier_census(const XcdBarrier& b) {
+    if (threadIdx.x == 0) { unsigned nloc, nx; xcd_barrier_complete(b.bar, b.x, nloc, nx); b.st[0] = nloc; b.st[1] = nx; }
+    __syncthreads();
+}
 __device__ __forceinline__ void xcd_barrier(const XcdBarrier& b) {
     asm volatile("s_waitcnt vmcnt(0)" ::: "memory");
     __syncthreads();
@@ -259,7 +265,6 @@
         unsigned* bar = b.bar;
         __builtin_amdgcn_s_waitcnt(0);
         unsigned nloc = b.st[0], nx = b.st[1];
-        if (nloc == 0u) { xcd_barrier_complete(bar, b.x, nloc, nx); b.st[0] = nloc; b.st[1] = nx; }
         const unsigned old = xb_add(&bar[XB_XSUB(b.x)], 1u);
         const unsigned gen = old / nloc;
         if (old + 1u == (gen + 1u) * nloc) {
@@ -281,12 +286,13 @@
     __syncthreads();
 }
 
+struct Args { const float* in[24]; float* out; unsigned char* ws; int ph_lo, ph_hi; };
 struct Frame {
     LAS unsigned char* lds;
     volatile LAS unsigned* MISC;
     gu32* ctl;
     int tid, lane, wave, vcu, G;
-    const float *in_0, *in_1, *in_2, *in_3, *in_4, *in_5, *in_6, *in_7, *in_8, *in_9, *in_10, *in_11, *in_12, *in_13, *in_14, *in_15, *in_16, *in_17, *in_18, *in_19, *in_20, *in_21, *in_22, *in_23; float* out; unsigned char* ws;
+    const struct Args* a; float* out; unsigned char* ws;
 };
 __device__ __forceinline__ float wave_sum(float v) {
 #pragma unroll
@@ -300,7 +306,7 @@
     const int unit = F.wave * F.G + (int)blockIdx.x;
     const bool has = unit < 576;
     const int n0 = unit * 16, m = F.lane & 15, g = F.lane >> 4;
-    const float* wada = F.in_7;
+    const float* wada = F.a->in[7];
     f32x4 acc[9];
 #pragma unroll
     for (int i = 0; i < 9; ++i) acc[i] = (f32x4){0.f, 0.f, 0.f, 0.f};
@@ -317,7 +323,7 @@
             const int gi = F.tid + 512 * i, row = gi >> 5, kg = gi & 31;
             v4u o = (v4u){0u, 0u, 0u, 0u};
             if (row < NSEQ) {
-                const float* c = (row < NB ? F.in_5 + (size_t)row * D : F.in_6 + (size_t)(row - NB) * D) + kc * 256 + kg * 8;
+                const float* c = (row < NB ? F.a->in[5] + (size_t)row * D : F.a->in[6] + (size_t)(row - NB) * D) + kc * 256 + kg * 8;
                 const f32x4 a = *(const f32x4*)c, b = *(const f32x4*)(c + 4);
                 o.x = pk2(silu_f(a.x), silu_f(a.y)); o.y = pk2(silu_f(a.z), silu_f(a.w)); o.z = pk2(silu_f(b.x), silu_f(b.y)); o.w = pk2(silu_f(b.z), silu_f(b.w));
             }
@@ -339,7 +345,7 @@
         LDS_WAIT(); __syncthreads();
     }
     if (has) {
-        const f32x4 bv = *(const f32x4*)(F.in_8 + n0 + 4 * g);
+        const f32x4 bv = *(const f32x4*)(F.a->in[8] + n0 + 4 * g);
         float* mod = (float*)(F.ws + WS_MOD);
 #pragma unroll
         for (int nt = 0; nt < 9; ++nt) { const int s = 16 * nt + m; if (s < NSEQ) *(f32x4*)(mod + (size_t)s * MODW + n0 + 4 * g) = acc[nt] + bv; }
@@ -357,30 +363,77 @@
         *(GAS v4u*)(WT + (size_t)(dst_row0 + n) * K + k0 + 8 * c) = o; }
     LDS_WAIT(); asm volatile("" ::: "memory");
 }
-__device__ __forceinline__ void p0_convert(Frame& F) {
+template <int W>
+__device__ __forceinline__ void p_convert(Frame& F) {
     LAS float* scr = (LAS float*)(F.lds + RING_OFF + F.wave * 16384);
     const int gw = F.vcu * NWAVES + F.wave, NGW = F.G * NWAVES;
     constexpr int I_U = 16 * 88, I_D = 44 * 32, I_IN = 16 * 112, I_O = 16 * 32;
-    constexpr int NITEMS = 4 * I_U + 2 * I_D + I_IN + I_O;
+    constexpr int NITEMS = W == 0 ? 2 * I_U + I_D + I_IN + I_O : 2 * I_U + I_D;
+    const float* wg = W == 0 ? F.a->in[11] : F.a->in[14]; const float* wu = W == 0 ? F.a->in[12] : F.a->in[15]; const float* wd = W == 0 ? F.a->in[13] : F.a->in[16];
+    bf16* WU = (bf16*)(F.ws + (W == 0 ? WS_W1U : WS_W2U)); bf16* WD = (bf16*)(F.ws + (W == 0 ? WS_W1D : WS_W2D));
     for (int it = gw; it < NITEMS; it += NGW) {
         int r = it;
-        if (r < 4 * I_U) { const int w = r / I_U; r -= w * I_U; const int kb = r / 88, nb = r % 88;
-            transpose_item(w == 0 ? F.in_11 : w == 1 ? F.in_12 : w == 2 ? F.in_14 : F.in_15, FF, 32 * nb, (bf16*)(F.ws + (w < 2 ? WS_W1U : WS_W2U)), D, 256 * (nb >> 2) + 32 * (nb & 3) + 128 * (w & 1), kb, scr, F.lane); continue; }
-        r -= 4 * I_U;
-        if (r < 2 * I_D) { const int w = r / I_D; r -= w * I_D; const int kb = r / 32, nb = r % 32;
-            transpose_item(w == 0 ? F.in_13 : F.in_16, D, 32 * nb, (bf16*)(F.ws + (w == 0 ? WS_W1D : WS_W2D)), FF, 32 * nb, kb, scr, F.lane); continue; }
-        r -= 2 * I_D;
-        if (r < I_IN) { const int kb = r / 112, nb = r % 112;
-            transpose_item(F.in_17, PROJ, nb < 48 ? 32 * nb : 1544 + 32 * (nb - 48), (bf16*)(F.ws + WS_WIN), D, nb < 48 ? 32 * nb : 1536 + 32 * (nb - 48), kb, scr, F.lane); continue; }
-        r -= I_IN;
-        { const int kb = r / 32, nb = r % 32; transpose_item(F.in_23, D, 32 * nb, (bf16*)(F.ws + WS_WOUT), D, 32 * nb, kb, scr, F.lane); }
+        if (r < 2 * I_U) { const int w = r / I_U; r -= w * I_U; const int kb = r / 88, nb = r % 88;
+            transpose_item(w == 0 ? wg : wu, FF, 32 * nb, WU, D, 256 * (nb >> 2) + 32 * (nb & 3) + 128 * w, kb, scr, F.lane); continue; }
+        r -= 2 * I_U;
+        if (r < I_D) { const int kb = r / 32, nb = r % 32; transpose_item(wd, D, 32 * nb, WD, FF, 32 * nb, kb, scr, F.lane); continue; }
+        r -= I_D;
+        if (W == 0) {
+            if (r < I_IN) { const int kb = r / 112, nb = r % 112;
+                transpose_item(F.a->in[17], PROJ, nb < 48 ? 32 * nb : 1544 + 32 * (nb - 48), (bf16*)(F.ws + WS_WIN), D, nb < 48 ? 32 * nb : 1536 + 32 * (nb - 48), kb, scr, F.lane); continue; }
+            r -= I_IN;
+            { const int kb = r / 32, nb = r % 32; transpose_item(F.a->in[23], D, 32 * nb, (bf16*)(F.ws + WS_WOUT), D, 32 * nb, kb, scr, F.lane); }
+        }
+    }
+}
+template <int K>
+__device__ __forceinline__ void sample_gemm(Frame& F, const bf16* A, const bf16* Bt, bf16* C) {
+    static_assert(K % 256 == 0, "K split over 8 waves in 32-deep steps");
+    int tid_l = F.tid; asm volatile("" : "+v"(tid_l));
+    const int tid = tid_l, lane = tid & 63, wave = F.wave, m = lane & 15, g = lane >> 4;
+    for (int tile = (int)blockIdx.x; tile < 256; tile += F.G) {
+        const int rm = tile >> 4, cn = tile & 15;
+        const bf16* a0 = A + (size_t)(32 * rm + m) * K + wave * (K / 8) + 8 * g;
+        const bf16* b0 = Bt + (size_t)(64 * cn + m) * K + wave * (K / 8) + 8 * g;
+        f32x4 acc[2][4];
+#pragma unroll
+        for (int i = 0; i < 2; ++i)
+#pragma unroll
+            for (int j = 0; j < 4; ++j) acc[i][j] = (f32x4){0.f, 0.f, 0.f, 0.f};
+#pragma unroll 2
+        for (int ks = 0; ks < K / 256; ++ks) {
+            bf16x8 a[2], b[4];
+#pragma unroll
+            for (int i = 0; i < 2; ++i) a[i] = *(const GAS bf16x8*)(a0 + (size_t)(16 * i) * K + 32 * ks);
+#pragma unroll
+            for (int j = 0; j < 4; ++j) b[j] = *(const GAS bf16x8*)(b0 + (size_t)(16 * j) * K + 32 * ks);
+#pragma unroll
+            for (int i = 0; i < 2; ++i)
+#pragma unroll
+                for (int j = 0; j < 4; ++j) acc[i][j] = __builtin_amdgcn_mfma_f32_16x16x32_bf16(a[i], b[j], acc[i][j], 0, 0, 0);
+        }
+        LAS float* red = (LAS float*)(F.lds + RING_OFF);
+#pragma unroll
+        for (int i = 0; i < 2; ++i)
+#pragma unroll
+            for (int j = 0; j < 4; ++j)
+#pragma unroll
+                for (int r = 0; r < 4; ++r) red[(wave * 32 + 16 * i + 4 * g + r) * 64 + 16 * j + m] = acc[i][j][r];
+        LDS_WAIT(); __syncthreads();
+        const int row = tid >> 4, c4 = (tid & 15) * 4;
+        f32x4 s = (f32x4){0.f, 0.f, 0.f, 0.f};
+#pragma unroll
+        for (int w = 0; w < 8; ++w) s = s + *(const LAS f32x4*)(red + (w * 32 + row) * 64 + c4);
+        v2u o; o.x = pk2(s.x, s.y); o.y = pk2(s.z, s.w);
+        *(GAS v2u*)(C + (size_t)(32 * rm + row) * D + 64 * cn + c4) = o;
+        LDS_WAIT(); __syncthreads();
     }
 }
 __device__ __forceinline__ void p1_mod(Frame& F) {
     const int gw = F.vcu * NWAVES + F.wave, NGW = F.G * NWAVES;
     const float* mod = (const float*)(F.ws + WS_MOD); bf16* XM = (bf16*)(F.ws + WS_XM);
     for (int m = gw; m < M; m += NGW) {
-        const float* xr = m < MP ? F.in_0 + (size_t)m * D : F.in_1 + (size_t)(m - MP) * D;
+        const float* xr = m < MP ? F.a->in[0] + (size_t)m * D : F.a->in[1] + (size_t)(m - MP) * D;
         const float* ms = mod + (size_t)seq_of(m) * MODW;
 #pragma unroll
         for (int j = 0; j < 4; ++j) { const int d = 4 * F.lane + 256 * j;
@@ -389,61 +442,75 @@
             *(GAS v2u*)(XM + (size_t)m * D + d) = w; }
     }
 }
-template <int I>
+template <int I, bool AB, int NR>
+__device__ __forceinline__ void ln_rows(Frame& F, int m0, float yscale, LAS float* W8) {
+    const float* mod = (const float*)(F.ws + WS_MOD); bf16* XM = (bf16*)(F.ws + WS_XM); const bf16* Y = (const bf16*)(F.ws + WS_Y);
+    const float* ms = mod + (size_t)seq_of(m0) * MODW + I * 3 * D;
+    const int lane = F.lane;
+    f32x4 gt[4], lg[4], lb[4], sh[4], sc[4];
+#pragma unroll
+    for (int j = 0; j < 4; ++j) { const int d = 4 * lane + 256 * j;
+        gt[j] = *(const f32x4*)(ms + 2 * D + d) * yscale; lg[j] = *(const f32x4*)(F.a->in[9] + I * D + d); lb[j] = *(const f32x4*)(F.a->in[10] + I * D + d);
+        if (I < 2) { sh[j] = *(const f32x4*)(ms + 3 * D + d); sc[j] = *(const f32x4*)(ms + 4 * D + d) + 1.0f; } }
+    f32x4 xn[4]; v2u yn[4];
+#define LN_LOAD(m_) do { const float* xr_ = (I == 0) ? ((m_) < MP ? F.a->in[0] + (size_t)(m_) * D : F.a->in[1] + (size_t)((m_) - MP) * D) : F.out + (size_t)(m_) * D; \
+        _Pragma("unroll") for (int j = 0; j < 4; ++j) { const int d = 4 * lane + 256 * j; xn[j] = *(const f32x4*)(xr_ + d); yn[j] = *(const GAS v2u*)(Y + (size_t)(m_) * D + d); } } while (0)
+    LN_LOAD(m0);
+#pragma unroll 1
+    for (int i = 0; i < NR; ++i) {
+        const int m = m0 + i;
+        f32x4 v[4]; float s = 0.f;
+#pragma unroll
+        for (int j = 0; j < 4; ++j) { const f32x4 y = (f32x4){bf_lo(yn[j].x), bf_hi(yn[j].x), bf_lo(yn[j].y), bf_hi(yn[j].y)};
+            v[j] = xn[j] * ALPHA + gt[j] * y; s += (v[j].x + v[j].y) + (v[j].z + v[j].w); }
+        if (i + 1 < NR) LN_LOAD(m + 1);
+        const float mean = wave_sum(s) * (1.f / D); float s2 = 0.f;
+#pragma unroll
+        for (int j = 0; j < 4; ++j) { v[j] = v[j] - mean; s2 += (v[j].x * v[j].x + v[j].y * v[j].y) + (v[j].z * v[j].z + v[j].w * v[j].w); }
+        const float rstd = 1.f / sqrtf(wave_sum(s2) * (1.f / D) + LN_EPS);
+        float ab[8]; f32x4 uu[4];
+#pragma unroll
+        for (int j = 0; j < 4; ++j) { const int d = 4 * lane + 256 * j;
+            const f32x4 o = v[j] * rstd * lg[j] + lb[j];
+            *(f32x4*)(F.out + (size_t)m * D + d) = o;
+            if (I < 2) { const f32x4 u = o * sc[j] + sh[j]; v2u w; w.x = pk2(u.x, u.y); w.y = pk2(u.z, u.w);
+                *(GAS v2u*)(XM + (size_t)m * D + d) = w; uu[j] = u; }
+        }
+        if (AB) {
+#pragma unroll
+            for (int q = 0; q < 8; ++q) { float a_ = 0.f;
+#pragma unroll
+                for (int j = 0; j < 4; ++j) { const f32x4 wv = *(const LAS f32x4*)(W8 + q * D + 4 * lane + 256 * j); a_ += (uu[j].x * wv.x + uu[j].y * wv.y) + (uu[j].z * wv.z + uu[j].w * wv.w); }
+                asm volatile("" : "+v"(a_));
+                ab[q] = wave_sum(a_); }
+            if (lane < 4) { const int h = lane; float a = h == 0 ? ab[0] : h == 1 ? ab[1] : h == 2 ? ab[2] : ab[3], b = h == 0 ? ab[4] : h == 1 ? ab[5] : h == 2 ? ab[6] : ab[7];
+                const float z = a + F.a->in[20][h]; const float sp = z > 20.f ? z : log1pf(__expf(z));
+                float* GB = (float*)(F.ws + WS_GB);
+                GB[(size_t)m * 4 + h] = -__expf(F.a->in[19][h]) * sp;
+                GB[(size_t)M * 4 + (size_t)m * 4 + h] = 1.f / (1.f + __expf(-b)); }
+        }
+    }
+#undef LN_LOAD
+}
+template <int I, bool AB = (I == 0)>
 __device__ __forceinline__ void ln_pass(Frame& F, float yscale) {
     const int gw = F.vcu * NWAVES + F.wave, NGW = F.G * NWAVES;
-    const float* mod = (const float*)(F.ws + WS_MOD); bf16* XM = (bf16*)(F.ws + WS_XM); const bf16* Y = (const bf16*)(F.ws + WS_Y);
-    const float* lg = F.in_9 + I * D; const float* lb = F.in_10 + I * D;
     LAS float* W8 = (LAS float*)(F.lds + RING_OFF);
-    if (I == 0) {
-        for (int e = F.tid; e < 8 * D; e += NWAVES * 64) { const int d = e >> 3, j = e & 7; W8[j * D + d] = F.in_17[(size_t)d * PROJ + QKV + j]; }
+    if (AB) {
+        for (int e = F.tid; e < 8 * D; e += NWAVES * 64) { const int d = e >> 3, j = e & 7; W8[j * D + d] = F.a->in[17][(size_t)d * PROJ + QKV + j]; }
         LDS_WAIT(); __syncthreads();
     }
-    for (int m = gw; m < M; m += NGW) {
-        const float* xr = (I == 0) ? (m < MP ? F.in_0 + (size_t)m * D : F.in_1 + (size_t)(m - MP) * D) : F.out + (size_t)m * D;
-        const float* ms = mod + (size_t)seq_of(m) * MODW + I * 3 * D;
-        f32x4 v[4]; float s = 0.f;
-#pragma unroll
-        for (int j = 0; j < 4; ++j) { const int d = 4 * F.lane + 256 * j;
-            const f32x4 x = *(const f32x4*)(xr + d), gt = *(const f32x4*)(ms + 2 * D + d); const v2u yw = *(const GAS v2u*)(Y + (size_t)m * D + d);
-            const f32x4 y = (f32x4){bf_lo(yw.x), bf_hi(yw.x), bf_lo(yw.y), bf_hi(yw.y)};
-            v[j] = x * ALPHA + gt * y * yscale; s += (v[j].x + v[j].y) + (v[j].z + v[j].w); }
-        const float mean = wave_sum(s) * (1.f / D); float s2 = 0.f;
-#pragma unroll
-        for (int j = 0; j < 4; ++j) { v[j] = v[j] - mean; s2 += (v[j].x * v[j].x + v[j].y * v[j].y) + (v[j].z * v[j].z + v[j].w * v[j].w); }
-        const float rstd = 1.f / sqrtf(wave_sum(s2) * (1.f / D) + LN_EPS);
-        float ab[8];
-#pragma unroll
-        for (int q = 0; q < 8; ++q) ab[q] = 0.f;
-#pragma unroll
-        for (int j = 0; j < 4; ++j) { const int d = 4 * F.lane + 256 * j;
-            const f32x4 o = v[j] * rstd * *(const f32x4*)(lg + d) + *(const f32x4*)(lb + d);
-            *(f32x4*)(F.out + (size_t)m * D + d) = o;
-            if (I < 2) { const f32x4 sh = *(const f32x4*)(ms + 3 * D + d), sc = *(const f32x4*)(ms + 4 * D + d);
-                const f32x4 u = o * (sc + 1.0f) + sh; v2u w; w.x = pk2(u.x, u.y); w.y = pk2(u.z, u.w);
-                *(GAS v2u*)(XM + (size_t)m * D + d) = w;
-                if (I == 0) {
-#pragma unroll
-                    for (int q = 0; q < 8; ++q) { const f32x4 wv = *(const LAS f32x4*)(W8 + q * D + d); ab[q] += (u.x * wv.x + u.y * wv.y) + (u.z * wv.z + u.w * wv.w); } } }
-        }
-        if (I == 0) {
-#pragma unroll
-            for (int q = 0; q < 8; ++q) ab[q] = wave_sum(ab[q]);
-            if (F.lane < 4) { const int h = F.lane; float a = h == 0 ? ab[0] : h == 1 ? ab[1] : h == 2 ? ab[2] : ab[3], b = h == 0 ? ab[4] : h == 1 ? ab[5] : h == 2 ? ab[6] : ab[7];
-                const float z = a + F.in_20[h]; const float sp = z > 20.f ? z : log1pf(__expf(z));
-                float* GB = (float*)(F.ws + WS_GB);
-                GB[(size_t)m * 4 + h] = -__expf(F.in_19[h]) * sp;
-                GB[(size_t)M * 4 + (size_t)m * 4 + h] = 1.f / (1.f + __expf(-b)); }
-        }
-    }
-    if (I == 0) { LDS_WAIT(); __syncthreads(); }
-}
-constexpr int PC_OG = 1536, PC_SB = 2048, PC_SC = 2560, PC_SH = 3072;
+    for (int m0 = 8 * gw; m0 < MP; m0 += 8 * NGW) ln_rows<I, AB, 8>(F, m0, yscale, W8);
+    for (int m = MP + gw; m < M; m += NGW) ln_rows<I, AB, 1>(F, m, yscale, W8);
+    if (AB) { LDS_WAIT(); __syncthreads(); }
+}
+constexpr int PQ_LD = 1536, PR_LD = 2048, PR_OG = 0, PR_SB = 512, PR_SC = 1024, PR_SH = 1536;
+constexpr size_t WS_PQ = WS_HP, WS_PR = WS_HP + (size_t)M * PQ_LD * 2, WS_TAIL = WS_HP + (size_t)M * NIN * 2;
 constexpr size_t FRB_AW = WS_Y, FRB_AQD = WS_Y + 16 * MiB;
-constexpr size_t FRB_AQK = WS_HP + (size_t)M * NIN * 2, FRB_GL = FRB_AQK + 8 * MiB;
-static_assert(FRB_AQD + 16 * MiB <= WS_HP && FRB_GL + 4096 <= WS_END, "fragment map");
+constexpr size_t FRB_AQK = WS_TAIL, FRB_U = WS_TAIL + 8 * MiB, FRB_GL = WS_TAIL + 24 * MiB;
+constexpr size_t FRB_SH = WS_PQ;
+static_assert(FRB_AQD + 16 * MiB <= WS_HP && FRB_GL + 4096 <= WS_END && (size_t)32 * MiB <= (size_t)MP * PQ_LD * 2, "fragment map");
 __device__ __forceinline__ unsigned char* fr_akd(const Frame& F) { return (unsigned char*)(F.out + O_SSM_S); }
-__device__ __forceinline__ unsigned char* fr_u(const Frame& F) { return (unsigned char*)(F.out + O_SSM_S) + 16 * MiB; }
 
 __device__ __forceinline__ void unpack8(const v4u w, float (&f)[8]) {
     f[0] = bf_lo(w.x); f[1] = bf_hi(w.x); f[2] = bf_lo(w.y); f[3] = bf_hi(w.y); f[4] = bf_lo(w.z); f[5] = bf_hi(w.z); f[6] = bf_lo(w.w); f[7] = bf_hi(w.w);
@@ -457,13 +524,27 @@
     LAS unsigned char* L = F.lds;
     LAS float* SCf = (LAS float*)(L + SC);
     LAS float* CWf = (LAS float*)(L + CW);
-    const bf16* P = (const bf16*)(F.ws + WS_HP);
+    const bf16* P = (const bf16*)(F.ws + WS_PQ);
     const float* GB = (const float*)(F.ws + WS_GB);
-    for (int p = tid; p < 67 * 48; p += 512) { const int r = p / 48, q = p % 48, part = q >> 4, c8 = q & 15, tok = r - 3;
-        v4u val = (v4u){0u, 0u, 0u, 0u};
-        if (n > 0 || tok >= 0) val = *(const GAS v4u*)(P + (size_t)(row0 + tok) * NIN + part * 512 + h * 128 + c8 * 8);
-        *(LAS v4u*)(L + RAW + r * RAWS + q * 16) = val; }
-    for (int e = tid; e < 1536; e += 512) { const int i = e / 384, q = e % 384; CWf[e] = F.in_18[i * QKV + (q >> 7) * 512 + h * 128 + (q & 127)]; }
+    {
+        v4u rv[7]; float cwv[3];
+#pragma unroll
+        for (int it = 0; it < 7; ++it) { const int p = tid + 512 * it, r = p / 48, q = p % 48, part = q >> 4, c8 = q & 15, tok = r - 3;
+            rv[it] = (v4u){0u, 0u, 0u, 0u};
+            if (p < 67 * 48 && (n > 0 || tok >= 0)) rv[it] = *(const GAS v4u*)(P + (size_t)(row0 + tok) * PQ_LD + part * 512 + h * 128 + c8 * 8); }
+#pragma unroll
+        for (int it = 0; it < 3; ++it) { const int e = tid + 512 * it, i = e / 384, q = e % 384; cwv[it] = F.a->in[18][i * QKV + (q >> 7) * 512 + h * 128 + (q & 127)]; }
+#pragma unroll
+        for (int it = 0; it < 7; ++it) { const int p = tid + 512 * it, r = p / 48, q = p % 48; if (p < 67 * 48) *(LAS v4u*)(L + RAW + r * RAWS + q * 16) = rv[it]; }
+        if (n == 31) {
+#pragma unroll
+            for (int it = 6; it < 7; ++it) { const int p = tid + 512 * it, r = p / 48, q = p % 48, part = q >> 4, c8 = q & 15;
+                if (p < 67 * 48 && r >= 64) { float x[8]; unpack8(rv[it], x); float* cq = F.out + O_CQ_P + ((size_t)b * 3 + (r - 64)) * QKV + part * 512 + h * 128 + c8 * 8;
+                    *(f32x4*)cq = (f32x4){x[0], x[1], x[2], x[3]}; *(f32x4*)(cq + 4) = (f32x4){x[4], x[5], x[6], x[7]}; } }
+        }
+#pragma unroll
+        for (int it = 0; it < 3; ++it) CWf[tid + 512 * it] = cwv[it];
+    }
     if (wave == 0) {
         const float gv = GB[(size_t)(row0 + lane) * 4 + h], bt = GB[(size_t)M * 4 + (size_t)(row0 + lane) * 4 + h];
         float gc = gv;
@@ -575,7 +656,7 @@
             x[i] = sum;
         }
         if (c < 128) {
-            unsigned char* U = fr_u(F) + (size_t)ci * 16384 + (size_t)(c >> 4) * 2048;
+            unsigned char* U = F.ws + FRB_U + (size_t)ci * 16384 + (size_t)(c >> 4) * 2048;
 #pragma unroll
             for (int mt = 0; mt < 4; ++mt)
 #pragma unroll
@@ -605,53 +686,133 @@
     }
     LDS_WAIT(); __syncthreads();
 }
+template <int ABL = 0>
 __device__ __forceinline__ void scan_phase(Frame& F) {
-    if (F.wave != 0) return;
-    constexpr int BUFB = 59392;
-    const int unit = (int)blockIdx.x, bh = unit >> 3, sl = unit & 7, b = bh >> 2, h = bh & 3, lane = F.lane, dvl = lane & 15, g = lane >> 4;
+    if ((int)blockIdx.x >= 64) return;
+    constexpr int BUFB = 40960;
+    const int unit = (int)blockIdx.x, bh = unit & 31, half = unit >> 5, lane = F.lane, wave = F.wave;
     LAS unsigned char* L = F.lds;
-    const unsigned char* gAW = F.ws + FRB_AW + (size_t)bh * 32 * 16384 + lane * 16;
-    const unsigned char* gAQD = F.ws + FRB_AQD + (size_t)bh * 32 * 16384 + lane * 16;
-    const unsigned char* gAKD = fr_akd(F) + (size_t)bh * 32 * 16384 + lane * 16;
-    const unsigned char* gAQK = F.ws + FRB_AQK + (size_t)bh * 32 * 8192 + lane * 16;
-    const unsigned char* gU = fr_u(F) + (size_t)bh * 32 * 16384 + (size_t)sl * 2048 + lane * 16;
-    const float* GL = (const float*)(F.ws + FRB_GL) + bh * 32;
-    bf16* MIX = (bf16*)(F.ws + WS_XM);
-#define SCAN_ISSUE(n_, buf_) do { LAS unsigned char* B_ = L + (buf_) * BUFB; \
-        _Pragma("unroll") for (int f_ = 0; f_ < 16; ++f_) __builtin_amdgcn_global_load_lds((const unsigned*)(gAW + (size_t)(n_) * 16384 + f_ * 1024), (LAS unsigned*)(B_ + f_ * 1024), 16, 0, 0); \
-        _Pragma("unroll") for (int f_ = 0; f_ < 16; ++f_) __builtin_amdgcn_global_load_lds((const unsigned*)(gAQD + (size_t)(n_) * 16384 + f_ * 1024), (LAS unsigned*)(B_ + 16384 + f_ * 1024), 16, 0, 0); \
-        _Pragma("unroll") for (int f_ = 0; f_ < 16; ++f_) __builtin_amdgcn_global_load_lds((const unsigned*)(gAKD + (size_t)(n_) * 16384 + f_ * 1024), (LAS unsigned*)(B_ + 32768 + f_ * 1024), 16, 0, 0); \
-        _Pragma("unroll") for (int f_ = 0; f_ < 8; ++f_) __builtin_amdgcn_global_load_lds((const unsigned*)(gAQK + (size_t)(n_) * 8192 + f_ * 1024), (LAS unsigned*)(B_ + 49152 + f_ * 1024), 16, 0, 0); \
-        _Pragma("unroll") for (int f_ = 0; f_ < 2; ++f_) __builtin_amdgcn_global_load_lds((const unsigned*)(gU + (size_t)(n_) * 16384 + f_ * 1024), (LAS unsigned*)(B_ + 57344 + f_ * 1024), 16, 0, 0); } while (0)
-    f32x4 St[8];
-#pragma unroll
-    for (int t = 0; t < 8; ++t) St[t] = (f32x4){0.f, 0.f, 0.f, 0.f};
-    SCAN_ISSUE(0, 0);
-    float gl_next = __hip_atomic_load(GL, __ATOMIC_RELAXED, __HIP_MEMORY_SCOPE_AGENT);
-    for (int n = 0; n < 32; ++n) {
+    if (wave >= 4) {
+        const int lw = wave - 4;
+        const unsigned char* src[10];
+#pragma unroll
+        for (int i = 0; i < 10; ++i) { const int p = 10 * lw + i;
+            src[i] = (p < 16 ? F.ws + FRB_AW + (size_t)p * 1024 : p < 32 ? fr_akd(F) + (size_t)(p - 16) * 1024 : F.ws + FRB_U + (size_t)half * 8192 + (size_t)(p - 32) * 1024) + (size_t)bh * 32 * 16384 + lane * 16; }
+#define SCAN_ISSUE(c_, buf_) do { _Pragma("unroll") for (int i_ = 0; i_ < 10; ++i_) \
+            __builtin_amdgcn_global_load_lds((const unsigned*)(src[i_] + (size_t)(c_) * 16384), (LAS unsigned*)(L + (buf_) * BUFB + (10 * lw + i_) * 1024), 16, 0, 0); } while (0)
+        if (!(ABL & 8)) { SCAN_ISSUE(0, 0); SCAN_ISSUE(1, 1); }
+        int nb = 2;
+        for (int n = 0; n < 32; ++n) {
+            if (!(ABL & 8)) asm volatile("s_waitcnt vmcnt(10)" ::: "memory");
+            __builtin_amdgcn_s_barrier();
+            asm volatile("" ::: "memory");
+            const int c = n + 2 < 32 ? n + 2 : 31;
+            if (!(ABL & 8)) SCAN_ISSUE(c, nb); nb = nb == 2 ? 0 : nb + 1;
+        }
         asm volatile("s_waitcnt vmcnt(0)" ::: "memory");
-        asm volatile("" : "+v"(gl_next));
-        const float gl = gl_next;
-        if (n + 1 < 32) { SCAN_ISSUE(n + 1, (n + 1) & 1); gl_next = __hip_atomic_load(GL + n + 1, __ATOMIC_RELAXED, __HIP_MEMORY_SCOPE_AGENT); }
-        const LAS unsigned char* B = L + (n & 1) * BUFB + lane * 16;
-        bf16x8 Bs[4];
-#pragma unroll
-        for (int s = 0; s < 4; ++s) { v4u w; w.x = pk2(St[2 * s][0], St[2 * s][1]); w.y = pk2(St[2 * s][2], St[2 * s][3]); w.z = pk2(St[2 * s + 1][0], St[2 * s + 1][1]); w.w = pk2(St[2 * s + 1][2], St[2 * s + 1][3]);
-            Bs[s] = __builtin_bit_cast(bf16x8, w); }
+#undef SCAN_ISSUE
+    } else {
+        const int dvl = lane & 15, g = lane >> 4, sl = 4 * half + wave;
+        const float* GL = (const float*)(F.ws + FRB_GL) + bh * 32;
+        unsigned char* SH = F.ws + FRB_SH + ((size_t)bh * 32 * 8 + sl) * 4096 + lane * 16;
+        f32x4 St[8];
+#pragma unroll
+        for (int t = 0; t < 8; ++t) St[t] = (f32x4){0.f, 0.f, 0.f, 0.f};
+        const float glv = __hip_atomic_load(GL + (lane & 31), __ATOMIC_RELAXED, __HIP_MEMORY_SCOPE_AGENT);
+        int cb = 0;
+        for (int n = 0; n < 32; ++n) {
+            const float gl = __builtin_bit_cast(float, __builtin_amdgcn_readlane(__builtin_bit_cast(int, glv), n));
+            v4u Bw[4];
+#pragma unroll
+            for (int s = 0; s < 4; ++s) { Bw[s].x = pk2(St[2 * s][0], St[2 * s][1]); Bw[s].y = pk2(St[2 * s][2], St[2 * s][3]); Bw[s].z = pk2(St[2 * s + 1][0], St[2 * s + 1][1]); Bw[s].w = pk2(St[2 * s + 1][2], St[2 * s + 1][3]);
+                if (ABL & 1) asm volatile("" :: "v"(Bw[s])); else *(GAS v4u*)(SH + (size_t)n * 32768 + s * 1024) = Bw[s]; }
+            __builtin_amdgcn_s_barrier();
+            asm volatile("" ::: "memory");
+            const LAS unsigned char* B = L + cb * BUFB + lane * 16;
+            f32x4 accA[4];
+#pragma unroll
+            for (int mt = 0; mt < 4; ++mt) { accA[mt] = (f32x4){0.f, 0.f, 0.f, 0.f};
+#pragma unroll
+                for (int s = 0; s < 4; ++s) accA[mt] = __builtin_amdgcn_mfma_f32_16x16x32_bf16(*(const LAS bf16x8*)(B + (mt * 4 + s) * 1024), __builtin_bit_cast(bf16x8, Bw[s]), accA[mt], 0, 0, 0); }
+            f32x4 vn[4];
+#pragma unroll
+            for (int mt = 0; mt < 4; ++mt) { const v2u uw = *(const LAS v2u*)(L + cb * BUFB + 32768 + wave * 2048 + (mt * 64 + lane) * 8);
+                vn[mt] = (f32x4){bf_lo(uw.x), bf_hi(uw.x), bf_lo(uw.y), bf_hi(uw.y)} - accA[mt]; }
+            bf16x8 Bv[2];
+#pragma unroll
+            for (int s2 = 0; s2 < 2; ++s2) { v4u w; w.x = pk2(vn[2 * s2][0], vn[2 * s2][1]); w.y = pk2(vn[2 * s2][2], vn[2 * s2][3]); w.z = pk2(vn[2 * s2 + 1][0], vn[2 * s2 + 1][1]); w.w = pk2(vn[2 * s2 + 1][2], vn[2 * s2 + 1][3]);
+                Bv[s2] = __builtin_bit_cast(bf16x8, w); }
+#pragma unroll
+            for (int t = 0; t < 8; ++t) { St[t] = St[t] * gl;
+#pragma unroll
+                for (int s2 = 0; s2 < 2; ++s2) St[t] = __builtin_amdgcn_mfma_f32_16x16x32_bf16(*(const LAS bf16x8*)(B + 16384 + (t * 2 + s2) * 1024), Bv[s2], St[t], 0, 0, 0); }
+            cb = cb == 2 ? 0 : cb + 1;
+        }
+        float* So = F.out + O_SSM_P + (size_t)bh * 128 * 128;
+#pragma unroll
+        for (int t = 0; t < 8; ++t)
+#pragma unroll
+            for (int r = 0; r < 4; ++r) So[(size_t)(16 * t + 4 * g + r) * 128 + 16 * sl + dvl] = St[t][r];
+    }
+}
+__device__ __forceinline__ float dpp_add(float v, const int ctrl_sel) {
+    const int iv = __builtin_bit_cast(int, v); int o;
+    if (ctrl_sel == 0) o = __builtin_amdgcn_update_dpp(0, iv, 0xB1, 0xF, 0xF, true);
+    else if (ctrl_sel == 1) o = __builtin_amdgcn_update_dpp(0, iv, 0x4E, 0xF, 0xF, true);
+    else if (ctrl_sel == 2) o = __builtin_amdgcn_update_dpp(0, iv, 0x141, 0xF, 0xF, true);
+    else o = __builtin_amdgcn_update_dpp(0, iv, 0x140, 0xF, 0xF, true);
+    return v + __builtin_bit_cast(float, o);
+}
+__device__ __forceinline__ f32x4 row16_sum4(f32x4 v) {
+#pragma unroll
+    for (int st = 0; st < 4; ++st) { v.x = dpp_add(v.x, st); v.y = dpp_add(v.y, st); v.z = dpp_add(v.z, st); v.w = dpp_add(v.w, st); }
+    return v;
+}
+template <int ABL = 0>
+__device__ __forceinline__ void d3_phase(Frame& F) {
+    constexpr int BUFB = 57344, RED = 114688;
+    int tid_l = F.tid; asm volatile("" : "+v"(tid_l));
+    const int lane = tid_l & 63, wave = F.wave, dvl = lane & 15, g = lane >> 4;
+    LAS unsigned char* L = F.lds;
+    LAS float* red = (LAS float*)(L + RED);
+    bf16* MIX = (bf16*)(F.ws + WS_XM); const bf16* PR = (const bf16*)(F.ws + WS_PR);
+    const float gdn = F.a->in[21][16 * wave + dvl];
+    const int nk = (1024 - (int)blockIdx.x + F.G - 1) / F.G;
+#define D3_ISSUE(ci_, buf_) do { _Pragma("unroll") for (int i_ = 0; i_ < 7; ++i_) { const int p_ = 7 * wave + i_; \
+            const unsigned char* s_ = (p_ < 16 ? F.ws + FRB_AW + (size_t)(ci_) * 16384 + (size_t)p_ * 1024 : p_ < 32 ? F.ws + FRB_AQD + (size_t)(ci_) * 16384 + (size_t)(p_ - 16) * 1024 : \
+                                       p_ < 40 ? F.ws + FRB_AQK + (size_t)(ci_) * 8192 + (size_t)(p_ - 32) * 1024 : F.ws + FRB_U + (size_t)(ci_) * 16384 + (size_t)(p_ - 40) * 1024) + lane * 16; \
+            __builtin_amdgcn_global_load_lds((const unsigned*)s_, (LAS unsigned*)(L + (buf_) * BUFB + p_ * 1024), 16, 0, 0); } } while (0)
+#define D3_LOADS(ci_, dst_) do { const unsigned char* sh_ = F.ws + FRB_SH + ((size_t)(ci_) * 8 + wave) * 4096 + lane * 16; \
+            _Pragma("unroll") for (int s_ = 0; s_ < 4; ++s_) dst_[s_] = *(const GAS v4u*)(sh_ + s_ * 1024); } while (0)
+#define D3_OG(ci_) do { const int bh_ = (ci_) >> 5, n_ = (ci_) & 31, r0_ = (bh_ >> 2) * T + 64 * n_, h_ = bh_ & 3; \
+            _Pragma("unroll") for (int mt_ = 0; mt_ < 4; ++mt_) _Pragma("unroll") for (int r_ = 0; r_ < 4; ++r_) ogn[mt_][r_] = PR[(size_t)(r0_ + 16 * mt_ + 4 * g + r_) * PR_LD + PR_OG + h_ * 128 + 16 * wave + dvl]; } while (0)
+    v4u Bn[4]; unsigned short ogn[4][4];
+    if (nk > 0) { if (!(ABL & 8)) D3_ISSUE((int)blockIdx.x, 0); D3_LOADS((int)blockIdx.x, Bn); D3_OG((int)blockIdx.x); }
+    for (int k = 0; k < nk; ++k) {
+        const int ci = (int)blockIdx.x + k * F.G, bh = ci >> 5, n = ci & 31, b = bh >> 2, h = bh & 3, row0 = b * T + 64 * n;
+        asm volatile("s_waitcnt vmcnt(0)" ::: "memory");
+        __builtin_amdgcn_s_barrier();
+        asm volatile("" ::: "memory");
+        v4u Bw[4];
+#pragma unroll
+        for (int s = 0; s < 4; ++s) Bw[s] = Bn[s];
+        if (k + 1 < nk) { if (!(ABL & 8)) D3_ISSUE(ci + F.G, (k + 1) & 1); if (!(ABL & 16)) D3_LOADS(ci + F.G, Bn); }
+        unsigned short ogv[4][4];
+#pragma unroll
+        for (int mt = 0; mt < 4; ++mt)
+#pragma unroll
+            for (int r = 0; r < 4; ++r) ogv[mt][r] = ogn[mt][r];
+        if (k + 1 < nk) D3_OG(ci + F.G);
+        const LAS unsigned char* B = L + (k & 1) * BUFB + lane * 16;
         f32x4 accA[4], accO[4];
 #pragma unroll
-        for (int mt = 0; mt < 4; ++mt) { accA[mt] = (f32x4){0.f, 0.f, 0.f, 0.f}; accO[mt] = (f32x4){0.f, 0.f, 0.f, 0.f}; }
-#pragma unroll
-        for (int mt = 0; mt < 4; ++mt)
-#pragma unroll
-            for (int s = 0; s < 4; ++s) accA[mt] = __builtin_amdgcn_mfma_f32_16x16x32_bf16(*(const LAS bf16x8*)(B + (mt * 4 + s) * 1024), Bs[s], accA[mt], 0, 0, 0);
-#pragma unroll
-        for (int mt = 0; mt < 4; ++mt)
-#pragma unroll
-            for (int s = 0; s < 4; ++s) accO[mt] = __builtin_amdgcn_mfma_f32_16x16x32_bf16(*(const LAS bf16x8*)(B + 16384 + (mt * 4 + s) * 1024), Bs[s], accO[mt], 0, 0, 0);
+        for (int mt = 0; mt < 4; ++mt) { accA[mt] = (f32x4){0.f, 0.f, 0.f, 0.f}; accO[mt] = (f32x4){0.f, 0.f, 0.f, 0.f};
+#pragma unroll
+            for (int s = 0; s < 4; ++s) { accA[mt] = __builtin_amdgcn_mfma_f32_16x16x32_bf16(*(const LAS bf16x8*)(B + (mt * 4 + s) * 1024), __builtin_bit_cast(bf16x8, Bw[s]), accA[mt], 0, 0, 0);
+                accO[mt] = __builtin_amdgcn_mfma_f32_16x16x32_bf16(*(const LAS bf16x8*)(B + 16384 + (mt * 4 + s) * 1024), __builtin_bit_cast(bf16x8, Bw[s]), accO[mt], 0, 0, 0); } }
         f32x4 vn[4];
 #pragma unroll
-        for (int mt = 0; mt < 4; ++mt) { const v2u uw = *(const LAS v2u*)(L + (n & 1) * BUFB + 57344 + (mt * 64 + lane) * 8);
+        for (int mt = 0; mt < 4; ++mt) { const v2u uw = *(const LAS v2u*)(L + (k & 1) * BUFB + 40960 + wave * 2048 + (mt * 64 + lane) * 8);
             vn[mt] = (f32x4){bf_lo(uw.x), bf_hi(uw.x), bf_lo(uw.y), bf_hi(uw.y)} - accA[mt]; }
         bf16x8 Bv[2];
 #pragma unroll
@@ -660,71 +821,72 @@
 #pragma unroll
         for (int mt = 0; mt < 4; ++mt)
 #pragma unroll
-            for (int s2 = 0; s2 < 2; ++s2) accO[mt] = __builtin_amdgcn_mfma_f32_16x16x32_bf16(*(const LAS bf16x8*)(B + 49152 + (mt * 2 + s2) * 1024), Bv[s2], accO[mt], 0, 0, 0);
+            for (int s2 = 0; s2 < 2; ++s2) accO[mt] = __builtin_amdgcn_mfma_f32_16x16x32_bf16(*(const LAS bf16x8*)(B + 32768 + (mt * 2 + s2) * 1024), Bv[s2], accO[mt], 0, 0, 0);
+#pragma unroll
+        for (int mt = 0; mt < 4; ++mt) { f32x4 ss = accO[mt] * accO[mt];
+            ss = row16_sum4(ss);
+            if (dvl == 0) *(LAS f32x4*)(red + wave * 64 + 16 * mt + 4 * g) = ss; }
+        asm volatile("s_waitcnt lgkmcnt(0)" ::: "memory"); __builtin_amdgcn_s_barrier(); asm volatile("" ::: "memory");
+        f32x4 tot[4];
+#pragma unroll
+        for (int mt = 0; mt < 4; ++mt) { f32x4 pr[8];
+#pragma unroll
+            for (int w = 0; w < 8; ++w) pr[w] = *(const LAS f32x4*)(red + w * 64 + 16 * mt + 4 * g);
+            tot[mt] = ((pr[0] + pr[1]) + (pr[2] + pr[3])) + ((pr[4] + pr[5]) + (pr[6] + pr[7])); }
 #pragma unroll
         for (int mt = 0; mt < 4; ++mt)
 #pragma unroll
-            for (int r = 0; r < 4; ++r) MIX[(size_t)(b * T + 64 * n + 16 * mt + 4 * g + r) * D + h * 128 + 16 * sl + dvl] = (bf16)f2bf(accO[mt][r]);
-#pragma unroll
-        for (int t = 0; t < 8; ++t) { St[t] = St[t] * gl;
-#pragma unroll
-            for (int s2 = 0; s2 < 2; ++s2) St[t] = __builtin_amdgcn_mfma_f32_16x16x32_bf16(*(const LAS bf16x8*)(B + 32768 + (t * 2 + s2) * 1024), Bv[s2], St[t], 0, 0, 0); }
-    }
-#undef SCAN_ISSUE
-    float* So = F.out + O_SSM_P + (size_t)bh * 128 * 128;
-#pragma unroll
-    for (int t = 0; t < 8; ++t)
-#pragma unroll
-        for (int r = 0; r < 4; ++r) So[(size_t)(16 * t + 4 * g + r) * 128 + 16 * sl + dvl] = St[t][r];
-}
-__device__ __forceinline__ void p8_rows(Frame& F) {
-    const int gw = F.vcu * NWAVES + F.wave, NGW = F.G * NWAVES, lane = F.lane;
-    bf16* MIX = (bf16*)(F.ws + WS_XM); const bf16* P = (const bf16*)(F.ws + WS_HP);
+            for (int r = 0; r < 4; ++r) { const int tk = 16 * mt + 4 * g + r;
+                const float rn = rsqrtf(tot[mt][r] * (1.f / 128.f) + 1e-6f);
+                const float ogf = __builtin_bit_cast(float, (unsigned)ogv[mt][r] << 16);
+                const unsigned ov = pk2(accO[mt][r] * rn * gdn * silu_f(ogf), 0.f) & 0xffffu;
+                if (ABL & 1) asm volatile("" :: "v"(ov)); else MIX[(size_t)(row0 + tk) * D + h * 128 + 16 * wave + dvl] = (bf16)ov; }
+    }
+    asm volatile("s_waitcnt vmcnt(0) lgkmcnt(0)" ::: "memory"); __builtin_amdgcn_s_barrier();
+#undef D3_ISSUE
+#undef D3_LOADS
+#undef D3_OG
+}
+__device__ __forceinline__ void sc_rows(Frame& F, int first_wg) {
+    const int gw = ((int)blockIdx.x - first_wg) * NWAVES + F.wave, NGW = (F.G - first_wg) * NWAVES, lane = F.lane;
+    if (gw < 0) return;
+    bf16* MIX = (bf16*)(F.ws + WS_XM); const bf16* PR = (const bf16*)(F.ws + WS_PR);
+    f32x4 w0[3], w1[3];
+#pragma unroll
+    for (int i = 0; i < 3; ++i) { w0[i] = *(const f32x4*)(F.a->in[22] + i * 512 + lane * 8); w1[i] = *(const f32x4*)(F.a->in[22] + i * 512 + lane * 8 + 4); }
     for (int m = gw; m < M; m += NGW) {
         const bool prm = m < MP; const int t = prm ? (m & (T - 1)) : ((m - MP) & 3), sq = prm ? (m >> 11) : ((m - MP) >> 2);
-        if (prm) {
-            float o[8], og[8]; unpack8(*(const GAS v4u*)(MIX + (size_t)m * D + lane * 8), o); unpack8(*(const GAS v4u*)(P + (size_t)m * NIN + PC_OG + lane * 8), og);
-            float ss = 0.f;
-#pragma unroll
-            for (int e = 0; e < 8; ++e) ss += o[e] * o[e];
-#pragma unroll
-            for (int of = 1; of < 16; of <<= 1) ss += __shfl_xor(ss, of);
-            const float rn = rsqrtf(ss * (1.f / 128.f) + 1e-6f);
-            const f32x4 g0 = *(const f32x4*)(F.in_21 + (lane & 15) * 8), g1 = *(const f32x4*)(F.in_21 + (lane & 15) * 8 + 4);
-            const float gg[8] = {g0.x, g0.y, g0.z, g0.w, g1.x, g1.y, g1.z, g1.w};
-            float r[8];
-#pragma unroll
-            for (int e = 0; e < 8; ++e) r[e] = o[e] * rn * gg[e] * silu_f(og[e]);
-            *(GAS v4u*)(MIX + (size_t)m * D + lane * 8) = (v4u){pk2(r[0], r[1]), pk2(r[2], r[3]), pk2(r[4], r[5]), pk2(r[6], r[7])};
-        }
+        v4u cw[3], hw[3]; f32x4 sa[2], sbq[2];
+#pragma unroll
+        for (int i = 0; i < 3; ++i) { const int tt = t - 2 + i; cw[i] = (v4u){0u, 0u, 0u, 0u}; hw[i] = cw[i];
+            if (tt >= 0) { cw[i] = *(const GAS v4u*)(PR + (size_t)(m - 2 + i) * PR_LD + PR_SC + lane * 8); hw[i] = *(const GAS v4u*)(PR + (size_t)(m - 2 + i) * PR_LD + PR_SH + lane * 8); } }
+        const v4u sbw = *(const GAS v4u*)(PR + (size_t)m * PR_LD + PR_SB + lane * 8);
+        if (!prm && t < 2) {
+#pragma unroll
+            for (int i = 0; i < 2; ++i) { sa[i] = (f32x4){0.f, 0.f, 0.f, 0.f}; sbq[i] = sa[i];
+                if (t - 2 + i < 0) { const float* sb = F.a->in[4] + ((size_t)sq * 2 + (t + i)) * 512 + lane * 8; sa[i] = *(const f32x4*)sb; sbq[i] = *(const f32x4*)(sb + 4); } } }
         float zc[8], z2[8];
 #pragma unroll
         for (int e = 0; e < 8; ++e) zc[e] = 0.f;
 #pragma unroll
         for (int i = 0; i < 3; ++i) { const int tt = t - 2 + i; float z[8];
-            if (tt >= 0) { float c[8], hh[8]; unpack8(*(const GAS v4u*)(P + (size_t)(m - 2 + i) * NIN + PC_SC + lane * 8), c); unpack8(*(const GAS v4u*)(P + (size_t)(m - 2 + i) * NIN + PC_SH + lane * 8), hh);
+            if (tt >= 0) { float c[8], hh[8]; unpack8(cw[i], c); unpack8(hw[i], hh);
 #pragma unroll
                 for (int e = 0; e < 8; ++e) z[e] = c[e] * hh[e]; }
-            else if (!prm) { const float* sb = F.in_4 + ((size_t)sq * 2 + (2 + tt)) * 512 + lane * 8; const f32x4 a = *(const f32x4*)sb, bq = *(const f32x4*)(sb + 4);
-                z[0] = a.x; z[1] = a.y; z[2] = a.z; z[3] = a.w; z[4] = bq.x; z[5] = bq.y; z[6] = bq.z; z[7] = bq.w; }
+            else if (!prm && i < 2) { z[0] = sa[i].x; z[1] = sa[i].y; z[2] = sa[i].z; z[3] = sa[i].w; z[4] = sbq[i].x; z[5] = sbq[i].y; z[6] = sbq[i].z; z[7] = sbq[i].w; }
             else {
 #pragma unroll
                 for (int e = 0; e < 8; ++e) z[e] = 0.f; }
-            const f32x4 w0 = *(const f32x4*)(F.in_22 + i * 512 + lane * 8), w1 = *(const f32x4*)(F.in_22 + i * 512 + lane * 8 + 4);
-            zc[0] += z[0] * w0.x; zc[1] += z[1] * w0.y; zc[2] += z[2] * w0.z; zc[3] += z[3] * w0.w; zc[4] += z[4] * w1.x; zc[5] += z[5] * w1.y; zc[6] += z[6] * w1.z; zc[7] += z[7] * w1.w;
+            zc[0] += z[0] * w0[i].x; zc[1] += z[1] * w0[i].y; zc[2] += z[2] * w0[i].z; zc[3] += z[3] * w0[i].w; zc[4] += z[4] * w1[i].x; zc[5] += z[5] * w1[i].y; zc[6] += z[6] * w1[i].z; zc[7] += z[7] * w1[i].w;
             if (i == 2) {
 #pragma unroll
                 for (int e = 0; e < 8; ++e) z2[e] = z[e]; }
         }
-        float sb[8]; unpack8(*(const GAS v4u*)(P + (size_t)m * NIN + PC_SB + lane * 8), sb);
+        float sb[8]; unpack8(sbw, sb);
         *(GAS v4u*)(MIX + (size_t)m * D + 512 + lane * 8) = (v4u){pk2(sb[0] * zc[0], sb[1] * zc[1]), pk2(sb[2] * zc[2], sb[3] * zc[3]), pk2(sb[4] * zc[4], sb[5] * zc[5]), pk2(sb[6] * zc[6], sb[7] * zc[7])};
         const int Tg = prm ? T : TS;
-        if (t >= Tg - 2) { float* cm = F.out + (prm ? O_CM_P : O_CM_S) + ((size_t)(prm ? sq : sq) * 2 + (t - (Tg - 2))) * 512 + lane * 8;
+        if (t >= Tg - 2) { float* cm = F.out + (prm ? O_CM_P : O_CM_S) + ((size_t)sq * 2 + (t - (Tg - 2))) * 512 + lane * 8;
             *(f32x4*)cm = (f32x4){z2[0], z2[1], z2[2], z2[3]}; *(f32x4*)(cm + 4) = (f32x4){z2[4], z2[5], z2[6], z2[7]}; }
-        if (t >= Tg - 3) { float* cq = F.out + (prm ? O_CQ_P : O_CQ_S) + ((size_t)sq * 3 + (t - (Tg - 3))) * QKV;
-#pragma unroll
-            for (int j = 0; j < 3; ++j) { float q[8]; unpack8(*(const GAS v4u*)(P + (size_t)m * NIN + j * 512 + lane * 8), q);
-                *(f32x4*)(cq + j * 512 + lane * 8) = (f32x4){q[0], q[1], q[2], q[3]}; *(f32x4*)(cq + j * 512 + lane * 8 + 4) = (f32x4){q[4], q[5], q[6], q[7]}; } }
     }
 }
 __device__ __forceinline__ void p8_sample_unit(Frame& F, int unit) {
@@ -735,15 +897,25 @@
     LAS float* RED = Lf + 1536;
     LAS float* SCAL = Lf + 2048;
     LAS float* OB = Lf + 2080;
-    const bf16* P = (const bf16*)(F.ws + WS_HP); const float* GB = (const float*)(F.ws + WS_GB);
+    const bf16* P = (const bf16*)(F.ws + WS_PQ); const bf16* PR = (const bf16*)(F.ws + WS_PR); const float* GB = (const float*)(F.ws + WS_GB);
     const int m0 = MP + 4 * sq;
+    const int kq = tid >> 7, dv = tid & 127;
+    float S[32];
+    const float* S0 = F.a->in[2] + ((size_t)(sq * 4 + h) * 128 + 32 * kq) * 128 + dv;
+#pragma unroll
+    for (int i = 0; i < 32; ++i) S[i] = S0[(size_t)i * 128];
+    float decv[4], btv[4];
+#pragma unroll
+    for (int t = 0; t < 4; ++t) { decv[t] = GB[(size_t)(m0 + t) * 4 + h]; btv[t] = GB[(size_t)M * 4 + (size_t)(m0 + t) * 4 + h]; }
     if (tid < 384) { const int part = tid >> 7, ch = tid & 127, c = part * 512 + h * 128 + ch;
         float xp[7];
 #pragma unroll
-        for (int i = 0; i < 3; ++i) xp[i] = F.in_3[((size_t)sq * 3 + i) * QKV + c];
-#pragma unroll
-        for (int t = 0; t < 4; ++t) xp[3 + t] = __builtin_bit_cast(float, (unsigned)P[(size_t)(m0 + t) * NIN + c] << 16);
-        const float w0 = F.in_18[c], w1 = F.in_18[QKV + c], w2 = F.in_18[2 * QKV + c], w3 = F.in_18[3 * QKV + c];
+        for (int i = 0; i < 3; ++i) xp[i] = F.a->in[3][((size_t)sq * 3 + i) * QKV + c];
+#pragma unroll
+        for (int t = 0; t < 4; ++t) xp[3 + t] = __builtin_bit_cast(float, (unsigned)P[(size_t)(m0 + t) * PQ_LD + c] << 16);
+#pragma unroll
+        for (int t = 1; t < 4; ++t) F.out[O_CQ_S + ((size_t)sq * 3 + (t - 1)) * QKV + c] = xp[3 + t];
+        const float w0 = F.a->in[18][c], w1 = F.a->in[18][QKV + c], w2 = F.a->in[18][2 * QKV + c], w3 = F.a->in[18][3 * QKV + c];
 #pragma unroll
         for (int t = 0; t < 4; ++t) QKV_[(part * 4 + t) * 128 + ch] = silu_f(xp[t] * w0 + xp[t + 1] * w1 + xp[t + 2] * w2 + xp[t + 3] * w3); }
     LDS_WAIT(); __syncthreads();
@@ -752,14 +924,9 @@
         const float ss = wave_sum(a * a + bq * bq); const float rn = rsqrtf(ss + 1e-6f) * (part == 0 ? 0.08838834764831845f : 1.0f);
         QKV_[(part * 4 + t) * 128 + lane] = a * rn; QKV_[(part * 4 + t) * 128 + 64 + lane] = bq * rn; }
     LDS_WAIT(); __syncthreads();
-    const int kq = tid >> 7, dv = tid & 127;
-    float S[32];
-    const float* S0 = F.in_2 + ((size_t)(sq * 4 + h) * 128 + 32 * kq) * 128 + dv;
-#pragma unroll
-    for (int i = 0; i < 32; ++i) S[i] = S0[(size_t)i * 128];
-#pragma unroll 1
+#pragma unroll
     for (int t = 0; t < 4; ++t) {
-        const float dec = __expf(GB[(size_t)(m0 + t) * 4 + h]), bt = GB[(size_t)M * 4 + (size_t)(m0 + t) * 4 + h];
+        const float dec = __expf(decv[t]), bt = btv[t];
         const LAS float* qv = QKV_ + (0 * 4 + t) * 128 + 32 * kq; const LAS float* kv = QKV_ + (1 * 4 + t) * 128 + 32 * kq;
         float ks = 0.f;
 #pragma unroll
@@ -783,12 +950,12 @@
     if (wave < 4) { const int t = wave; const float a = OB[t * 128 + lane], bq = OB[t * 128 + 64 + lane];
         const float rn = rsqrtf(wave_sum(a * a + bq * bq) * (1.f / 128.f) + 1e-6f);
         bf16* MIX = (bf16*)(F.ws + WS_XM);
-        const float og0 = __builtin_bit_cast(float, (unsigned)P[(size_t)(m0 + t) * NIN + PC_OG + h * 128 + lane] << 16), og1 = __builtin_bit_cast(float, (unsigned)P[(size_t)(m0 + t) * NIN + PC_OG + h * 128 + 64 + lane] << 16);
-        MIX[(size_t)(m0 + t) * D + h * 128 + lane] = (bf16)f2bf(a * rn * F.in_21[lane] * silu_f(og0));
-        MIX[(size_t)(m0 + t) * D + h * 128 + 64 + lane] = (bf16)f2bf(bq * rn * F.in_21[64 + lane] * silu_f(og1)); }
+        const float og0 = __builtin_bit_cast(float, (unsigned)PR[(size_t)(m0 + t) * PR_LD + PR_OG + h * 128 + lane] << 16), og1 = __builtin_bit_cast(float, (unsigned)PR[(size_t)(m0 + t) * PR_LD + PR_OG + h * 128 + 64 + lane] << 16);
+        MIX[(size_t)(m0 + t) * D + h * 128 + lane] = (bf16)f2bf(a * rn * F.a->in[21][lane] * silu_f(og0));
+        MIX[(size_t)(m0 + t) * D + h * 128 + 64 + lane] = (bf16)f2bf(bq * rn * F.a->in[21][64 + lane] * silu_f(og1)); }
     LDS_WAIT(); __syncthreads();
 }
-struct Args { const float* in[24]; float* out; unsigned char* ws; int ph_lo, ph_hi; };
+__device__ __forceinline__ int opaque_i(int v) { asm volatile("" : "+v"(v)); return __builtin_amdgcn_readfirstlane(v); }
 constexpr int N_PHASES = 14;
 __global__ void __launch_bounds__(NWAVES * 64, 2) mk_fwd(Args args) {
     extern __shared__ __attribute__((aligned(16))) unsigned char lds[];
@@ -797,60 +964,96 @@
     F.MISC = (volatile LAS unsigned*)(F.lds + MISC_OFF);
     F.tid = threadIdx.x; F.lane = F.tid & 63; F.wave = __builtin_amdgcn_readfirstlane(F.tid >> 6);
     F.G = gridDim.x; { const int bx = blockIdx.x; F.vcu = (F.G % 8 == 0) ? (bx % 8) * (F.G / 8) + bx / 8 : bx; }
-    F.in_0 = args.in[0]; F.in_1 = args.in[1]; F.in_2 = args.in[2]; F.in_3 = args.in[3]; F.in_4 = args.in[4]; F.in_5 = args.in[5]; F.in_6 = args.in[6]; F.in_7 = args.in[7]; F.in_8 = args.in[8]; F.in_9 = args.in[9]; F.in_10 = args.in[10]; F.in_11 = args.in[11];
-    F.in_12 = args.in[12]; F.in_13 = args.in[13]; F.in_14 = args.in[14]; F.in_15 = args.in[15]; F.in_16 = args.in[16]; F.in_17 = args.in[17]; F.in_18 = args.in[18]; F.in_19 = args.in[19]; F.in_20 = args.in[20]; F.in_21 = args.in[21]; F.in_22 = args.in[22]; F.in_23 = args.in[23];
+    F.a = &args;
     F.out = args.out; F.ws = args.ws;
     F.ctl = (gu32*)(F.ws + WS_CTL);
     for (int u = F.tid; u < (LDS_BYTES - LDSCTL_OFF) / 4; u += NWAVES * 64) ((LAS unsigned*)(F.lds + LDSCTL_OFF))[u] = 0u;
     __syncthreads();
     XcdBarrier bar = xcd_barrier_post((unsigned*)(F.ctl + CW_BAR), F.MISC + 8);
+    xcd_barrier_census(bar);
     const int lo = args.ph_lo, hi = args.ph_hi;
 #ifndef PHASE_MASK
 #define PHASE_MASK 0xFFFFF
 #endif
 #define IN(k) (((PHASE_MASK >> (k)) & 1) && lo <= (k) && (k) < hi)
+#ifndef REP_MASK
+#define REP_MASK 0
+#endif
+#ifndef PROBE
+#define PROBE 0
+#endif
+#ifndef SCAN_ABL
+#define SCAN_ABL 0
+#endif
+#ifndef D3_ABL
+#define D3_ABL 0
+#endif
+#ifndef REP_SUB
+#define REP_SUB 0
+#endif
 #define FRESH() do { int t_ = threadIdx.x; asm volatile("" : "+v"(t_)); F.tid = t_; F.lane = t_ & 63; } while (0)
-#define SEAM(k) do { if (IN(k) && IN((k) + 1)) xcd_barrier(bar); } while (0)
+#if REP_MASK
+#define PHASE_BEGIN(k) _Pragma("unroll 1") for (int rep_ = 0; rep_ < 1 + ((REP_MASK >> (k)) & 1); ++rep_) { if (rep_) xcd_barrier(bar); FRESH();
+#else
+#define PHASE_BEGIN(k) if (IN(k)) { const int rep_ = 0; (void)rep_; FRESH();
+#endif
+#define PHASE_END(k) } if (IN(k) && IN((k) + 1)) xcd_barrier(bar);
     bf16* const XM = (bf16*)(F.ws + WS_XM); bf16* const Yb = (bf16*)(F.ws + WS_Y); bf16* const HB = (bf16*)(F.ws + WS_HP);
 
-    if (IN(0)) { FRESH(); p0_ada(F); p0_convert(F); } SEAM(0);
-    if (IN(1)) { FRESH(); p1_mod(F); } SEAM(1);
-    if (IN(2)) { FRESH();
+    PHASE_BEGIN(0) p0_ada(F); p_convert<0>(F); p_convert<1>(F); PHASE_END(0)
+    PHASE_BEGIN(1) p1_mod(F); PHASE_END(1)
+    PHASE_BEGIN(2)
         pg8::Gemm g{XM, (const bf16*)(F.ws + WS_W1U), M, NUP, D}; pg8::StaticOrder S; S.init(M, NUP, F.G, (int)blockIdx.x);
         pg8::EpiSwiglu E{HB, FF};
-        pg8::gemm_phase<pg8::EpiSwiglu, pg8::StaticOrder, true, true>(F.lds + RING_OFF, g, S, E);
-    } SEAM(2);
-    if (IN(3)) { FRESH();
-        pg8::Gemm g{HB, (const bf16*)(F.ws + WS_W1D), M, D, FF}; pg8::StaticOrder S; S.init(M, D, F.G, (int)blockIdx.x);
-        pg8::EpiBf16P E{Yb, D};
+        pg8::gemm_phase<pg8::EpiSwiglu, pg8::StaticOrder, true, true>(F.lds + RING_OFF, g, S, E); PHASE_END(2)
+    PHASE_BEGIN(3)
+        pg8::Gemm g{HB, (const bf16*)(F.ws + WS_W1D), MP, D, FF}; pg8::StaticOrder S; S.init(MP, D, F.G, (int)blockIdx.x);
+        pg8::EpiBf16P E{Yb, D, 0, nullptr, 0};
         pg8::gemm_phase<pg8::EpiBf16P, pg8::StaticOrder, true, true>(F.lds + RING_OFF, g, S, E);
-    } SEAM(3);
-    if (IN(4)) { FRESH(); ln_pass<0>(F, 0.5f); } SEAM(4);
-    if (IN(5)) { FRESH();
+        sample_gemm<FF>(F, HB + (size_t)MP * FF, (const bf16*)(F.ws + WS_W1D), Yb + (size_t)MP * D); PHASE_END(3)
+    PHASE_BEGIN(4) if (rep_ == 0) ln_pass<0>(F, 0.5f); else ln_pass<0, false>(F, 0.5f); PHASE_END(4)
+    PHASE_BEGIN(5)
         pg8::Gemm g{XM, (const bf16*)(F.ws + WS_WIN), M, NIN, D}; pg8::StaticOrder S; S.init(M, NIN, F.G, (int)blockIdx.x);
-        pg8::EpiBf16P E{HB, NIN};
+        pg8::EpiBf16P E{(bf16*)(F.ws + WS_PQ), PQ_LD, 6, (bf16*)(F.ws + WS_PR), PR_LD};
+        pg8::gemm_phase<pg8::EpiBf16P, pg8::StaticOrder, true, true>(F.lds + RING_OFF, g, S, E); PHASE_END(5)
+    PHASE_BEGIN(6) for (int ci = (int)blockIdx.x; ci < 1024; ci += F.G) d1_unit(F, ci); PHASE_END(6)
+    PHASE_BEGIN(7) if (!(rep_ && (REP_SUB & 1))) { if (rep_) scan_phase<SCAN_ABL>(F); else scan_phase<0>(F); } if (!(rep_ && (REP_SUB & 2))) sc_rows(F, 64); PHASE_END(7)
+    PHASE_BEGIN(8) if (!(rep_ && (REP_SUB & 1))) { if (rep_) d3_phase<D3_ABL>(F); else d3_phase<0>(F); } if (!(rep_ && (REP_SUB & 2))) for (int u = (int)blockIdx.x; u < 4 * NS; u += F.G) p8_sample_unit(F, u); PHASE_END(8)
+    PHASE_BEGIN(9)
+        pg8::Gemm g{XM, (const bf16*)(F.ws + WS_WOUT), MP, D, D}; pg8::StaticOrder S; S.init(MP, D, F.G, (int)blockIdx.x);
+        pg8::EpiBf16P E{Yb, D, 0, nullptr, 0};
         pg8::gemm_phase<pg8::EpiBf16P, pg8::StaticOrder, true, true>(F.lds + RING_OFF, g, S, E);
-    } SEAM(5);
-    if (IN(6)) { FRESH(); for (int ci = (int)blockIdx.x; ci < 1024; ci += F.G) d1_unit(F, ci); } SEAM(6);
-    if (IN(7)) { FRESH(); scan_phase(F); } SEAM(7);
-    if (IN(8)) { FRESH(); p8_rows(F); for (int u = (int)blockIdx.x; u < 4 * NS; u += F.G) p8_sample_unit(F, u); } SEAM(8);
-    if (IN(9)) { FRESH();
-        pg8::Gemm g{XM, (const bf16*)(F.ws + WS_WOUT), M, D, D}; pg8::StaticOrder S; S.init(M, D, F.G, (int)blockIdx.x);
-        pg8::EpiBf16P E{Yb, D};
-        pg8::gemm_phase<pg8::EpiBf16P, pg8::StaticOrder, true, true>(F.lds + RING_OFF, g, S, E);
-    } SEAM(9);
-    if (IN(10)) { FRESH(); ln_pass<1>(F, 1.0f); } SEAM(10);
-    if (IN(11)) { FRESH();
+        sample_gemm<D>(F, XM + (size_t)MP * D, (const bf16*)(F.ws + WS_WOUT), Yb + (size_t)MP * D); PHASE_END(9)
+    PHASE_BEGIN(10) ln_pass<1>(F, 1.0f); PHASE_END(10)
+    PHASE_BEGIN(11)
         pg8::Gemm g{XM, (const bf16*)(F.ws + WS_W2U), M, NUP, D}; pg8::StaticOrder S; S.init(M, NUP, F.G, (int)blockIdx.x);
         pg8::EpiSwiglu E{HB, FF};
-        pg8::gemm_phase<pg8::EpiSwiglu, pg8::StaticOrder, true, true>(F.lds + RING_OFF, g, S, E);
-    } SEAM(11);
-    if (IN(12)) { FRESH();
-        pg8::Gemm g{HB, (const bf16*)(F.ws + WS_W2D), M, D, FF}; pg8::StaticOrder S; S.init(M, D, F.G, (int)blockIdx.x);
-        pg8::EpiBf16P E{Yb, D};
+        pg8::gemm_phase<pg8::EpiSwiglu, pg8::StaticOrder, true, true>(F.lds + RING_OFF, g, S, E); PHASE_END(11)
+    PHASE_BEGIN(12)
+        pg8::Gemm g{HB, (const bf16*)(F.ws + WS_W2D), MP, D, FF}; pg8::StaticOrder S; S.init(MP, D, F.G, (int)blockIdx.x);
+        pg8::EpiBf16P E{Yb, D, 0, nullptr, 0};
         pg8::gemm_phase<pg8::EpiBf16P, pg8::StaticOrder, true, true>(F.lds + RING_OFF, g, S, E);
-    } SEAM(12);
-    if (IN(13)) { FRESH(); ln_pass<2>(F, 0.5f); }
+        sample_gemm<FF>(F, HB + (size_t)MP * FF, (const bf16*)(F.ws + WS_W2D), Yb + (size_t)MP * D); PHASE_END(12)
+    PHASE_BEGIN(13) ln_pass<2>(F, 0.5f); PHASE_END(13)
+#if PROBE == 1
+    for (int i_ = 0; i_ < 16; ++i_) xcd_barrier(bar);
+#elif PROBE == 2
+    xcd_barrier(bar);
+    if (F.tid == 0) { const float* GLp = (const float*)(F.ws + FRB_GL); int i_ = (int)blockIdx.x; float acc_ = 0.f;
+        for (int j_ = 0; j_ < 256; ++j_) { const float x_ = __hip_atomic_load(GLp + i_, __ATOMIC_RELAXED, __HIP_MEMORY_SCOPE_AGENT); acc_ += x_; i_ = (i_ + 37 + (x_ > 1e30f ? 1 : 0)) & 1023; }
+        if (acc_ == 123.456f) F.ws[WS_END - 1] = 1; }
+#elif PROBE == 4 || PROBE == 5
+    xcd_barrier(bar);
+    if (F.wave == 0 && (PROBE == 4 || blockIdx.x < 64)) { float a_ = (float)F.lane, b_ = 1.0001f;
+#pragma unroll 1
+        for (int j_ = 0; j_ < 1024; ++j_) { _Pragma("unroll") for (int q_ = 0; q_ < 16; ++q_) asm volatile("v_fma_f32 %0, %0, %1, %1" : "+v"(a_) : "v"(b_)); }
+        if (a_ == 123.456f) F.ws[WS_END - 1] = 1; }
+#elif PROBE == 3
+    xcd_barrier(bar);
+    if (F.tid == 0) { const float* GLp = (const float*)(F.ws + WS_PR); size_t i_ = (size_t)blockIdx.x * 65536; float acc_ = 0.f;
+        for (int j_ = 0; j_ < 256; ++j_) { const float x_ = GLp[i_]; acc_ += x_; i_ = (i_ + 1048583 + (x_ > 1e30f ? 1 : 0)) % (size_t)(16 * 1024 * 1024); }
+        if (acc_ == 123.456f) F.ws[WS_END - 1] = 1; }
+#endif
 #undef IN
 #undef SEAM
 }
```

Result: faster. 1.083 ms (-12.1%).
